# Performance work log

Hardware: AMD Instinct MI355X
Metric: run time of the kernel (lower is better)

The kernel has to match this reference:

```python
"""Hybrid streaming-encoder trunk: DEPTH layers, each
  x += 1/2 * postnorm(SwiGLU(prenorm(x)))                       (macaron FFN #1)
  x += postnorm(W_o( sig(g_A)*P_A(GLU(S5(u))) + sig(g_B)*P_B(ChunkAttn(q,k,v)) ))
  x += 1/2 * postnorm(SwiGLU(prenorm(x)))                       (macaron FFN #2)
where u, q, k, v, g_A, g_B all come from ONE combined input projection of the
prenormed residual stream. All mixing is chunk-causal with CHUNK=64.
Input x: (BATCH, SEQ, D_MODEL) float32. Output: (BATCH, SEQ, D_MODEL).
"""
import math
import jax, jax.numpy as jnp
from jax import lax

D_MODEL = 1024
BATCH = 16
SEQ = 4096
DEPTH = 4

CHUNK = 64
SSM_WIDTH = D_MODEL // 2
SSM_GROUP = 16
SSM_GROUPS = SSM_WIDTH // SSM_GROUP
SSM_STATE = 64
DT_MIN = 1e-3
DT_MAX = 1e-1
ATT_WIDTH = D_MODEL // 2
ATT_HEAD_DIM = 64
ATT_HEADS = ATT_WIDTH // ATT_HEAD_DIM
LEFT_CHUNKS = 8
BAND = (LEFT_CHUNKS + 1) * CHUNK
MAX_REL = 128
N_REL = 2 * MAX_REL + 1
D_FF = ((8 * D_MODEL // 3 + 127) // 128) * 128
IN_WIDTH = SSM_WIDTH + 3 * ATT_WIDTH + 2 * D_MODEL
RMS_EPS = 1e-6
MASK_VALUE = -1e30


def rmsnorm(x, g):
    xf = x.astype(jnp.float32)
    y = xf * lax.rsqrt(jnp.mean(xf * xf, axis=-1, keepdims=True) + RMS_EPS)
    return (y * g.astype(jnp.float32)).astype(x.dtype)


def swiglu(h, w_gate, w_up, w_down):
    return (jax.nn.silu(h @ w_gate) * (h @ w_up)) @ w_down


def s5_scan(u, lam_re, lam_im, log_dt, b_re, b_im, c_re, c_im, d_skip):
    """u: (B,S,SSM_WIDTH). Complex diagonal SSM per group, ZOH discretised.
    lam_*: (G,P); log_dt: (G,); b_*: (G,P,H); c_*: (G,H,P); d_skip: (G,H)."""
    dtype = u.dtype
    bsz, seq, _ = u.shape
    f32 = jnp.float32
    uf = u.astype(f32).reshape(bsz, seq, SSM_GROUPS, SSM_GROUP)
    lr, li = lam_re.astype(f32), lam_im.astype(f32)
    dt = jnp.exp(log_dt.astype(f32))[:, None]
    mag = jnp.exp(lr * dt)
    ang = li * dt
    ab_re, ab_im = mag * jnp.cos(ang), mag * jnp.sin(ang)
    nr, ni = ab_re - 1.0, ab_im
    den = lr * lr + li * li
    f_re = (nr * lr + ni * li) / den
    f_im = (ni * lr - nr * li) / den
    br, bi = b_re.astype(f32), b_im.astype(f32)
    bb_re = f_re[..., None] * br - f_im[..., None] * bi
    bb_im = f_re[..., None] * bi + f_im[..., None] * br
    bu_re = jnp.einsum('bsgh,gph->bsgp', uf, bb_re)
    bu_im = jnp.einsum('bsgh,gph->bsgp', uf, bb_im)
    a_re = jnp.broadcast_to(ab_re, (1, seq, SSM_GROUPS, SSM_STATE))
    a_im = jnp.broadcast_to(ab_im, (1, seq, SSM_GROUPS, SSM_STATE))

    def combine(left, right):
        la_re, la_im, lb_re, lb_im = left
        ra_re, ra_im, rb_re, rb_im = right
        return (ra_re * la_re - ra_im * la_im,
                ra_re * la_im + ra_im * la_re,
                ra_re * lb_re - ra_im * lb_im + rb_re,
                ra_re * lb_im + ra_im * lb_re + rb_im)

    _, _, s_re, s_im = lax.associative_scan(combine, (a_re, a_im, bu_re, bu_im), axis=1)
    y = (jnp.einsum('bsgp,ghp->bsgh', s_re, c_re.astype(f32))
         - jnp.einsum('bsgp,ghp->bsgh', s_im, c_im.astype(f32))
         + d_skip.astype(f32) * uf)
    return y.reshape(bsz, seq, SSM_WIDTH).astype(dtype)


def chunk_attention(q, k, v, rel_bias):
    """q,k,v: (B,S,H,Dh); rel_bias: (H,N_REL). Each chunk attends to itself
    and the previous LEFT_CHUNKS chunks. Returns (B,S,H*Dh)."""
    bsz, seq = q.shape[0], q.shape[1]
    n_chunks = seq // CHUNK
    pad = LEFT_CHUNKS * CHUNK
    kp = jnp.pad(k, ((0, 0), (pad, 0), (0, 0), (0, 0)))
    vp = jnp.pad(v, ((0, 0), (pad, 0), (0, 0), (0, 0)))
    qc = q.reshape(bsz, n_chunks, CHUNK, ATT_HEADS, ATT_HEAD_DIM).transpose(1, 0, 2, 3, 4)
    rel = (jnp.arange(CHUNK)[:, None] + pad) - jnp.arange(BAND)[None, :]
    rel_idx = jnp.clip(rel, -MAX_REL, MAX_REL) + MAX_REL
    bias = rel_bias.astype(jnp.float32)[:, rel_idx]
    scale = ATT_HEAD_DIM ** -0.5

    def one_chunk(args):
        c, q_blk = args
        start = c * CHUNK
        k_band = lax.dynamic_slice_in_dim(kp, start, BAND, axis=1)
        v_band = lax.dynamic_slice_in_dim(vp, start, BAND, axis=1)
        s = jnp.einsum('bqhd,bkhd->bhqk', q_blk, k_band).astype(jnp.float32) * scale + bias
        valid = (start - pad + jnp.arange(BAND)) >= 0
        s = jnp.where(valid, s, MASK_VALUE)
        p = jax.nn.softmax(s, axis=-1).astype(v.dtype)
        return jnp.einsum('bhqk,bkhd->bqhd', p, v_band)

    out = lax.map(one_chunk, (jnp.arange(n_chunks), qc))
    return out.transpose(1, 0, 2, 3, 4).reshape(bsz, seq, ATT_WIDTH)


def hybrid_mixer(h, w_in, lam_re, lam_im, log_dt, b_re, b_im, c_re, c_im, d_skip,
                 w_glu_val, w_glu_gate, w_out_ssm, rel_bias, w_out_att, w_o):
    bsz, seq, _ = h.shape
    proj = h @ w_in
    o1 = SSM_WIDTH
    o2 = o1 + ATT_WIDTH
    o3 = o2 + ATT_WIDTH
    o4 = o3 + ATT_WIDTH
    o5 = o4 + D_MODEL
    u, q, k, v, g_a, g_b = jnp.split(proj, [o1, o2, o3, o4, o5], axis=-1)
    y_a = jax.nn.gelu(s5_scan(u, lam_re, lam_im, log_dt, b_re, b_im, c_re, c_im, d_skip))
    y_a = ((y_a @ w_glu_val) * jax.nn.sigmoid(y_a @ w_glu_gate)) @ w_out_ssm
    hs = (bsz, seq, ATT_HEADS, ATT_HEAD_DIM)
    y_b = chunk_attention(q.reshape(hs), k.reshape(hs), v.reshape(hs), rel_bias) @ w_out_att
    merged = jax.nn.sigmoid(g_a) * y_a + jax.nn.sigmoid(g_b) * y_b
    return merged @ w_o


def setup_inputs(seed: int = 0) -> dict:
    key = jax.random.key(seed)
    ks = jax.random.split(key, 20)
    f32 = jnp.float32
    L, G, P, H = DEPTH, SSM_GROUPS, SSM_STATE, SSM_GROUP

    def nrm(k, shape, scale):
        return jax.random.normal(k, shape, f32) * scale

    x = jax.random.normal(ks[0], (BATCH, SEQ, D_MODEL), f32)
    norm_gains = 1.0 + nrm(ks[1], (L, 6, D_MODEL), 0.05)
    ffn_w_gate = nrm(ks[2], (L, 2, D_MODEL, D_FF), D_MODEL ** -0.5)
    ffn_w_up = nrm(ks[3], (L, 2, D_MODEL, D_FF), D_MODEL ** -0.5)
    ffn_w_down = nrm(ks[4], (L, 2, D_FF, D_MODEL), D_FF ** -0.5)
    w_in = nrm(ks[5], (L, D_MODEL, IN_WIDTH), D_MODEL ** -0.5)
    lam_re = -0.5 + nrm(ks[6], (L, G, P), 0.01)
    lam_im = jnp.pi * jnp.arange(P, dtype=f32) + nrm(ks[7], (L, G, P), 0.01)
    log_dt = math.log(DT_MIN) + jax.random.uniform(ks[8], (L, G), f32) * (math.log(DT_MAX) - math.log(DT_MIN))
    b_re = nrm(ks[9], (L, G, P, H), (2 * H) ** -0.5)
    b_im = nrm(ks[10], (L, G, P, H), (2 * H) ** -0.5)
    c_re = nrm(ks[11], (L, G, H, P), P ** -0.5)
    c_im = nrm(ks[12], (L, G, H, P), P ** -0.5)
    d_skip = nrm(ks[13], (L, G, H), 1.0)
    w_glu_val = nrm(ks[14], (L, SSM_WIDTH, SSM_WIDTH), SSM_WIDTH ** -0.5)
    w_glu_gate = nrm(ks[15], (L, SSM_WIDTH, SSM_WIDTH), SSM_WIDTH ** -0.5)
    w_out_ssm = nrm(ks[16], (L, SSM_WIDTH, D_MODEL), SSM_WIDTH ** -0.5)
    rel_bias = nrm(ks[17], (L, ATT_HEADS, N_REL), 0.1)
    w_out_att = nrm(ks[18], (L, ATT_WIDTH, D_MODEL), ATT_WIDTH ** -0.5)
    w_o = nrm(ks[19], (L, D_MODEL, D_MODEL), D_MODEL ** -0.5)
    return {"x": x, "norm_gains": norm_gains, "ffn_w_gate": ffn_w_gate,
            "ffn_w_up": ffn_w_up, "ffn_w_down": ffn_w_down, "w_in": w_in,
            "lam_re": lam_re, "lam_im": lam_im, "log_dt": log_dt,
            "b_re": b_re, "b_im": b_im, "c_re": c_re, "c_im": c_im,
            "d_skip": d_skip, "w_glu_val": w_glu_val, "w_glu_gate": w_glu_gate,
            "w_out_ssm": w_out_ssm, "rel_bias": rel_bias, "w_out_att": w_out_att,
            "w_o": w_o}


def reference(x, norm_gains, ffn_w_gate, ffn_w_up, ffn_w_down, w_in,
              lam_re, lam_im, log_dt, b_re, b_im, c_re, c_im, d_skip,
              w_glu_val, w_glu_gate, w_out_ssm, rel_bias, w_out_att, w_o):
    for l in range(DEPTH):
        g = norm_gains[l]
        f1 = swiglu(rmsnorm(x, g[0]), ffn_w_gate[l, 0], ffn_w_up[l, 0], ffn_w_down[l, 0])
        x = x + 0.5 * rmsnorm(f1, g[1])
        m = hybrid_mixer(rmsnorm(x, g[2]), w_in[l], lam_re[l], lam_im[l], log_dt[l],
                         b_re[l], b_im[l], c_re[l], c_im[l], d_skip[l],
                         w_glu_val[l], w_glu_gate[l], w_out_ssm[l],
                         rel_bias[l], w_out_att[l], w_o[l])
        x = x + rmsnorm(m, g[3])
        f2 = swiglu(rmsnorm(x, g[4]), ffn_w_gate[l, 1], ffn_w_up[l, 1], ffn_w_down[l, 1])
        x = x + 0.5 * rmsnorm(f2, g[5])
    return x
```

## Files before the change

kernel.hip:

```cpp
#include <hip/hip_runtime.h>
#include <hip/hip_cooperative_groups.h>
#include <cstdio>
#include <cstdint>
namespace cg = cooperative_groups;

#define LAS __attribute__((address_space(3)))
typedef unsigned short bf16_t;
typedef short bf16x8 __attribute__((ext_vector_type(8)));
typedef short s16x4 __attribute__((ext_vector_type(4)));
typedef float f32x4 __attribute__((ext_vector_type(4)));
typedef float f32x2 __attribute__((ext_vector_type(2)));
typedef float f32x16 __attribute__((ext_vector_type(16)));
typedef unsigned u32x4 __attribute__((ext_vector_type(4)));
typedef unsigned u32x2 __attribute__((ext_vector_type(2)));
typedef __bf16 bf2_t __attribute__((ext_vector_type(2)));
#define DI __device__ __forceinline__

constexpr int NTOK = 65536, DM = 1024, FF = 2816, NL = 4, NGRP = 32, SEQ = 4096;
constexpr float RMS_EPS = 1e-6f;
constexpr int NTHREADS = 512, NWAVES = 8;
constexpr int LDS_MAIN = 131072, LDS_BYTES = LDS_MAIN + 16;
#ifndef REP_GEMM
#define REP_GEMM 1
#endif
#ifndef REP_SYNC
#define REP_SYNC 1
#endif
#ifndef REP_EW
#define REP_EW 0
#endif
#ifndef REP_PRO
#define REP_PRO 1
#endif
#ifndef REP_CARRY
#define REP_CARRY 1
#endif
#ifndef REP_BUILD
#define REP_BUILD 1
#endif
#define GSYNC() do { _Pragma("unroll 1") for (int rs_ = 0; rs_ < REP_SYNC; ++rs_) xcd_barrier(xbar, wave); } while (0)
#ifndef REP_ATTN
#define REP_ATTN 1
#endif

constexpr size_t SZ_WGU = (size_t)5632 * 1024 * 2, SZ_WD = (size_t)1024 * 2816 * 2, SZ_WIN = (size_t)4096 * 1024 * 2;
constexpr size_t SZ_WGL = (size_t)1024 * 512 * 2, SZ_WOUT = (size_t)1024 * 1024 * 2, SZ_WO = (size_t)1024 * 1024 * 2;
constexpr size_t OFF_WGU = 0;
constexpr size_t OFF_WD = OFF_WGU + 8 * SZ_WGU;
constexpr size_t OFF_WIN = OFF_WD + 8 * SZ_WD;
constexpr size_t OFF_WGL = OFF_WIN + 4 * SZ_WIN;
constexpr size_t OFF_WOUT = OFF_WGL + 4 * SZ_WGL;
constexpr size_t OFF_WO = OFF_WOUT + 4 * SZ_WOUT;
constexpr size_t SZ_PW1 = (size_t)65 * 64 * 2 * 4;
constexpr size_t SZ_BB1 = (size_t)64 * 16 * 2 * 4;
constexpr size_t SZ_KE1 = (size_t)64 * 256 * 4;
constexpr size_t OFF_PW = OFF_WO + 4 * SZ_WO;
constexpr size_t OFF_BB = OFF_PW + 128 * SZ_PW1;
constexpr size_t OFF_KERN = OFF_BB + 128 * SZ_BB1;
constexpr size_t OFF_W1 = OFF_KERN + 128 * SZ_KE1;
constexpr size_t OFF_W2 = OFF_W1 + (size_t)32 * 256 * 1024 * 2;
constexpr size_t OFF_XN = OFF_W2 + (size_t)32 * 1024 * 1152 * 2;
constexpr size_t OFF_M1 = OFF_XN + (size_t)NTOK * 1024 * 2;
constexpr size_t OFF_SSP = OFF_M1 + (size_t)NTOK * 1024 * 2;
constexpr size_t OFF_OV = OFF_SSP + (size_t)64 * NTOK * 4;
constexpr size_t OFF_H = OFF_OV;
constexpr size_t OFF_U = OFF_OV;
constexpr size_t OFF_Q = OFF_U + (size_t)32 * 1024 * 1152 * 2;
constexpr size_t OFF_K = OFF_Q + (size_t)NTOK * 512 * 2;
constexpr size_t OFF_VT = OFF_K + (size_t)NTOK * 512 * 2;
constexpr size_t OFF_SB = OFF_VT + (size_t)NTOK * 512 * 2;
constexpr size_t OFF_S = OFF_SB + (size_t)NTOK * 1024 * 2;
constexpr size_t OV_MIX = OFF_S + (size_t)32 * 1024 * 128 * 4 - OFF_OV;
constexpr size_t OV_FFN = (size_t)NTOK * 2816 * 2;
constexpr size_t OFF_BAR = OFF_OV + (OV_MIX > OV_FFN ? OV_MIX : OV_FFN);
constexpr size_t BAR_BYTES = 16384;
constexpr size_t WS_END = OFF_BAR + BAR_BYTES;

DI const char* uni_ptr(const char* p) { const unsigned long long v = (unsigned long long)p; const unsigned lo = __builtin_amdgcn_readfirstlane((unsigned)v), hi = __builtin_amdgcn_readfirstlane((unsigned)(v >> 32)); return (const char*)(((unsigned long long)hi << 32) | lo); }
DI int opaque_tid(int wave_s) { int t = wave_s * 64 + (int)__builtin_amdgcn_mbcnt_hi(~0u, __builtin_amdgcn_mbcnt_lo(~0u, 0u)); asm volatile("" : "+v"(t)); return t; }
DI unsigned pk2(float a, float b) { f32x2 v = {a, b}; bf2_t r = __builtin_convertvector(v, bf2_t); return __builtin_bit_cast(unsigned, r); }
DI float bflo(unsigned u) { return __uint_as_float(u << 16); }
DI float bfhi(unsigned u) { return __uint_as_float(u & 0xffff0000u); }
DI float shx(float v, int lane, int o) { return __int_as_float(__builtin_amdgcn_ds_bpermute((lane ^ o) << 2, __float_as_int(v))); }
DI float wave_sum(float v, int lane) {
#pragma unroll
    for (int o = 1; o < 64; o <<= 1) v += shx(v, lane, o);
    return v;
}
DI float fsigmoid(float x) { return __builtin_amdgcn_rcpf(1.f + __expf(-x)); }
DI float fsilu(float x) { return x * fsigmoid(x); }
DI float fgelu_tanh(float x) { return x * fsigmoid(1.5957691216f * (x + 0.044715f * x * x * x)); }
DI u32x4 pack8(const f32x4 a, const f32x4 b) { u32x4 w; w.x = pk2(a[0], a[1]); w.y = pk2(a[2], a[3]); w.z = pk2(b[0], b[1]); w.w = pk2(b[2], b[3]); return w; }
DI void unpack8(const u32x4 w, f32x4& a, f32x4& b) { a = (f32x4){bflo(w.x), bfhi(w.x), bflo(w.y), bfhi(w.y)}; b = (f32x4){bflo(w.z), bfhi(w.z), bflo(w.w), bfhi(w.w)}; }


#define XB_TMO      128
#define XB_XCNT(j)  (256  + 64 * (j))
#define XB_XSUB(j)  (1280 + 64 * (j))
#define XB_XGEN(j)  (2304 + 64 * (j))
#define XB_TOP      3328
#define XB_TOPGEN   3392
#define XCD_BAR_WORDS 3456
#define XB_SPIN_CAP (1u << 20)
DI unsigned xb_ld(unsigned* p)              { return __hip_atomic_load(p, __ATOMIC_RELAXED, __HIP_MEMORY_SCOPE_AGENT); }
DI unsigned xb_add(unsigned* p, unsigned v) { return __hip_atomic_fetch_add(p, v, __ATOMIC_RELAXED, __HIP_MEMORY_SCOPE_AGENT); }
DI unsigned xb_xcc_id() { return (unsigned)__builtin_amdgcn_s_getreg((3 << 11) | 20) & 0xFu; }
#define XB_SPIN(cond, bar) do { unsigned _sp = 0; while (cond) { __builtin_amdgcn_s_sleep(1); \
    if ((++_sp & 255u) == 0u) { if (xb_ld(&(bar)[XB_TMO])) break; if (_sp > XB_SPIN_CAP) { atomicAdd(&(bar)[XB_TMO], 1u); break; } } } } while (0)
struct XcdBarrier { unsigned* bar; unsigned x; volatile LAS unsigned* st; };
DI void xcd_barrier_complete(unsigned* bar, unsigned x, unsigned& nloc, unsigned& nx) {
    const unsigned G = gridDim.x;
    unsigned sum, cnt, mine, sp = 0u;
    for (;;) {
        sum = 0u; cnt = 0u; mine = 0u;
#pragma unroll
        for (unsigned j = 0; j < 16; ++j) { const unsigned c = xb_ld(&bar[XB_XCNT(j)]); sum += c; cnt += (c > 0u) ? 1u : 0u; mine = (j == x) ? c : mine; }
        if (sum == G) break;
        __builtin_amdgcn_s_sleep(1);
        if ((++sp & 255u) == 0u) { if (xb_ld(&bar[XB_TMO])) break; if (sp > XB_SPIN_CAP) { atomicAdd(&bar[XB_TMO], 1u); break; } }
    }
    nloc = mine > 0u ? mine : 1u; nx = cnt > 0u ? cnt : 1u;
}
DI void xcd_barrier(const XcdBarrier& b, int wave_s) {
    asm volatile("s_waitcnt vmcnt(0)" ::: "memory");
    __syncthreads();
    if (opaque_tid(wave_s) == 0) {
        unsigned* bar = b.bar;
        __builtin_amdgcn_s_waitcnt(0);
        unsigned nloc = b.st[0], nx = b.st[1];
        if (nloc == 0u) { xcd_barrier_complete(bar, b.x, nloc, nx); b.st[0] = nloc; b.st[1] = nx; }
        const unsigned old = xb_add(&bar[XB_XSUB(b.x)], 1u);
        const unsigned gen = old / nloc;
        if (old + 1u == (gen + 1u) * nloc) {
            __builtin_amdgcn_fence(__ATOMIC_RELEASE, "agent");
            asm volatile("s_waitcnt vmcnt(0)" ::: "memory");
            const unsigned og = xb_add(&bar[XB_TOP], 1u);
            const unsigned tg = og / nx;
            if (og + 1u == (tg + 1u) * nx) xb_add(&bar[XB_TOPGEN], 1u);
            else XB_SPIN(xb_ld(&bar[XB_TOPGEN]) == tg, bar);
            __builtin_amdgcn_fence(__ATOMIC_ACQUIRE, "agent");
            xb_add(&bar[XB_XGEN(b.x)], 1u);
            asm volatile("s_waitcnt vmcnt(0)" ::: "memory");
        } else {
            XB_SPIN(xb_ld(&bar[XB_XGEN(b.x)]) == gen, bar);
            __builtin_amdgcn_fence(__ATOMIC_ACQUIRE, "agent");
            asm volatile("s_waitcnt vmcnt(0)" ::: "memory");
        }
    }
    __syncthreads();
}

namespace pg8 {
constexpr int BM = 256, BK = 64, HALF = 128, HTB = HALF * BK * 2, STAGE_BYTES = 8 * HTB, NXCD = 8, WGM = 8;
DI int lds_byte(int r, int c) { const int st = (r >> 4) * 2 + (c >> 5), rr = r & 15, cc = c & 31, ob = rr * 64 + cc * 2; return st * 1024 + (ob ^ (((ob >> 9) & 1) << 5)); }
DI void stage_rc(int b, int& R, int& C) { const int st = b / 1024, sb = b % 1024, swz = sb ^ (((sb >> 9) & 1) << 5); R = (st >> 1) * 16 + swz / 64; C = (st & 1) * 32 + (swz % 64) / 2; }
DI int perm32(int rho) { const int n = rho >> 4, i = rho & 15; return 8 * (i >> 2) + 4 * n + (i & 3); }

struct Unit { int pm, pn, pb; };
struct Gemm { const char* A; const char* B; int lda, ldb; size_t a_pm, a_pb, b_pn, b_pb; int nt0, ntstep; };
struct Order {
    int nM, nN, nB, nwg, G, c, mode;
    DI void init(int nM_, int nN_, int nB_, int mode_, int G_, int c_) { nM = nM_; nN = nN_; nB = nB_; mode = mode_; nwg = nM * nN * nB; G = G_; c = c_; }
    DI bool next(int i, Unit& u) const {
        const long L = (long)i * G + c; if (L >= nwg) return false;
        if (mode == 0) {
            int wgid = (int)L; { const int q = nwg / NXCD, r = nwg % NXCD, xcd = wgid % NXCD, off = wgid / NXCD; wgid = (xcd < r ? xcd * (q + 1) : r * (q + 1) + (xcd - r) * q) + off; }
            const int nig = WGM * nN, gid = wgid / nig, fm = gid * WGM, gsz = (nM - fm) < WGM ? (nM - fm) : WGM;
            u.pm = fm + ((wgid % nig) % gsz); u.pn = (wgid % nig) / gsz; u.pb = 0;
        } else {
            const int per = nM * nN, l = (int)L; u.pb = l / per; const int rem = l % per; u.pm = rem / nN; int pn = rem % nN;
            if (mode == 2 && (i & 1)) pn = nN - 1 - pn;
            u.pn = pn;
        }
        u.pm = __builtin_amdgcn_readfirstlane(u.pm); u.pn = __builtin_amdgcn_readfirstlane(u.pn); u.pb = __builtin_amdgcn_readfirstlane(u.pb);
        return true;
    }
};

template <class Epi>
DI void gemm_phase(LAS unsigned char* lds, const Gemm g, const Order& S, const Epi& E, int wave_s) {
    const int tid = opaque_tid(wave_s);
    const int wid = __builtin_amdgcn_readfirstlane(tid >> 6), lane = tid & 63, wr = wid >> 2, wc = wid & 3, fr = lane & 15, fq = lane >> 4;
    unsigned voffA[2], voffB[2];
#pragma unroll
    for (int i = 0; i < 2; ++i) { int R, C; stage_rc(tid * 16 + i * 8192, R, C); const int Rb = (R & ~31) + perm32(R & 31);
        voffA[i] = (unsigned)(R * g.lda + C) * 2u; voffB[i] = (unsigned)(Rb * g.ldb + C) * 2u; }
    const size_t kstep = (size_t)(BK * 2);
    const size_t hstepA = (size_t)HALF * g.lda * 2, hstepB = (size_t)HALF * g.ldb * 2;
    const unsigned ldsw = (unsigned)wid * 1024u;
    const int aoff = lds_byte(wr * 64 + fr, fq * 8), boff = lds_byte(wc * 32 + fr, fq * 8);
#define PG8_SA(b, h) (((b) * 2 + (h)) * HTB)
#define PG8_SB(b, h) ((4 + (b) * 2 + (h)) * HTB)
#define PG8_STAGE(bufoff, gbase, voff) do { _Pragma("unroll") for (int _i = 0; _i < 2; ++_i) \
        __builtin_amdgcn_global_load_lds((const unsigned*)((const char*)(gbase) + (voff)[_i]), (LAS unsigned*)(lds + (bufoff) + ldsw + _i * 8192), 16, 0, 0); } while (0)
#define PG8_LDA(dst, b, h) do { _Pragma("unroll") for (int m = 0; m < 4; ++m) _Pragma("unroll") for (int k = 0; k < 2; ++k) dst[m][k] = *(const LAS bf16x8*)(lds + PG8_SA(b, h) + aoff + m * 2048 + k * 1024); } while (0)
#define PG8_LDB(dst, b, h) do { _Pragma("unroll") for (int n = 0; n < 2; ++n) _Pragma("unroll") for (int k = 0; k < 2; ++k) dst[n][k] = *(const LAS bf16x8*)(lds + PG8_SB(b, h) + boff + n * 2048 + k * 1024); } while (0)
#define PG8_MMA(ai, bj, At, Bt) do { __builtin_amdgcn_s_setprio(1); _Pragma("unroll") for (int m = 0; m < 4; ++m) _Pragma("unroll") for (int n = 0; n < 2; ++n) _Pragma("unroll") for (int k = 0; k < 2; ++k) \
        acc[ai][bj][m][n] = __builtin_amdgcn_mfma_f32_16x16x32_bf16(Bt[n][k], At[m][k], acc[ai][bj][m][n], 0, 0, 0); __builtin_amdgcn_s_setprio(0); } while (0)
#define PG8_WAIT_V(n) asm volatile("s_waitcnt vmcnt(" #n ")" ::: "memory")
#define PG8_WAIT_L(n) asm volatile("s_waitcnt lgkmcnt(" #n ")" ::: "memory")
#define PG8_BAR __builtin_amdgcn_s_barrier()
#define PG8_SCHED __builtin_amdgcn_sched_barrier(0)
    Unit cur, nxt; int ui = 0;
    if (!S.next(0, cur)) return;
    f32x4 acc[2][2][4][2];
#pragma unroll
    for (int a = 0; a < 2; ++a)
#pragma unroll
        for (int b = 0; b < 2; ++b)
#pragma unroll
            for (int m = 0; m < 4; ++m)
#pragma unroll
                for (int n = 0; n < 2; ++n) acc[a][b][m][n] = (f32x4){0.f, 0.f, 0.f, 0.f};
    bf16x8 At[4][2], B0[2][2], B1[2][2];
    const char* cA = uni_ptr(g.A + (size_t)cur.pb * g.a_pb + (size_t)cur.pm * g.a_pm);
    const char* cB = uni_ptr(g.B + (size_t)cur.pb * g.b_pb + (size_t)cur.pn * g.b_pn);
    PG8_STAGE(PG8_SB(0, 0), cB, voffB); PG8_STAGE(PG8_SB(0, 1), cB + hstepB, voffB); PG8_STAGE(PG8_SA(0, 0), cA, voffA); PG8_STAGE(PG8_SA(0, 1), cA + hstepA, voffA);
    if (wr == 1) PG8_BAR;
    PG8_WAIT_V(2); PG8_BAR;
    PG8_STAGE(PG8_SB(1, 0), cB + kstep, voffB); PG8_STAGE(PG8_SA(1, 0), cA + kstep, voffA); PG8_STAGE(PG8_SB(1, 1), cB + hstepB + kstep, voffB);
    PG8_WAIT_V(6); PG8_BAR;
    for (;;) {
        const bool has_next = S.next(ui + 1, nxt);
        const char* nA = uni_ptr(has_next ? g.A + (size_t)nxt.pb * g.a_pb + (size_t)nxt.pm * g.a_pm : cA);
        const char* nB = uni_ptr(has_next ? g.B + (size_t)nxt.pb * g.b_pb + (size_t)nxt.pn * g.b_pn : cB);
        const int nt = g.nt0 + g.ntstep * cur.pn;
        for (int t = 0; t < nt; t += 2) {
            const bool last = (t == nt - 2);
            if constexpr (Epi::HAS_MID) { if (t == Epi::TMID) E.mid(acc, cur, wr, wc, fr, fq); }
            const char* a1 = cA + (size_t)(t + 1) * kstep;
            const char* a2 = last ? nA : cA + (size_t)(t + 2) * kstep; const char* b2 = last ? nB : cB + (size_t)(t + 2) * kstep;
            const char* a3 = a2 + kstep; const char* b3 = b2 + kstep;
            PG8_LDB(B0, 0, 0); PG8_LDB(B1, 0, 1); PG8_SCHED; PG8_LDA(At, 0, 0); PG8_STAGE(PG8_SA(1, 1), a1 + hstepA, voffA);
            PG8_WAIT_V(8); PG8_WAIT_L(0); PG8_BAR; PG8_MMA(0, 0, At, B0); PG8_MMA(0, 1, At, B1); PG8_BAR; PG8_SCHED;
            PG8_LDA(At, 0, 1); PG8_STAGE(PG8_SB(0, 0), b2, voffB); PG8_STAGE(PG8_SB(0, 1), b2 + hstepB, voffB); PG8_STAGE(PG8_SA(0, 0), a2, voffA);
            PG8_WAIT_V(8); PG8_WAIT_L(0); PG8_BAR; PG8_MMA(1, 0, At, B0); PG8_MMA(1, 1, At, B1); PG8_BAR; PG8_SCHED;
            PG8_LDB(B0, 1, 0); PG8_LDB(B1, 1, 1); PG8_SCHED; PG8_LDA(At, 1, 0); PG8_STAGE(PG8_SA(0, 1), a2 + hstepA, voffA);
            PG8_WAIT_V(8); PG8_WAIT_L(0); PG8_BAR; PG8_MMA(0, 0, At, B0); PG8_MMA(0, 1, At, B1); PG8_BAR; PG8_SCHED;
            PG8_LDA(At, 1, 1); PG8_STAGE(PG8_SB(1, 0), b3, voffB); PG8_STAGE(PG8_SB(1, 1), b3 + hstepB, voffB); PG8_STAGE(PG8_SA(1, 0), a3, voffA);
            PG8_WAIT_V(8); PG8_WAIT_L(0); PG8_BAR; PG8_MMA(1, 0, At, B0); PG8_MMA(1, 1, At, B1); PG8_BAR; PG8_SCHED;
        }
        if (wr == 0) PG8_BAR;
        E(acc, cur, wr, wc, fr, fq);
        if (!has_next) break;
#pragma unroll
        for (int a = 0; a < 2; ++a)
#pragma unroll
            for (int b = 0; b < 2; ++b)
#pragma unroll
                for (int m = 0; m < 4; ++m)
#pragma unroll
                    for (int n = 0; n < 2; ++n) acc[a][b][m][n] = (f32x4){0.f, 0.f, 0.f, 0.f};
        cur = nxt; cA = nA; cB = nB; ++ui;
        if (wr == 1) PG8_BAR;
    }
    PG8_WAIT_V(0);
    PG8_BAR;
#undef PG8_SA
#undef PG8_SB
#undef PG8_STAGE
#undef PG8_LDA
#undef PG8_LDB
#undef PG8_MMA
#undef PG8_WAIT_V
#undef PG8_WAIT_L
#undef PG8_BAR
#undef PG8_SCHED
}
}
using pg8::Unit;
typedef f32x4 AccT[2][2][4][2];

template <int ACT> struct EpiGated {
    static constexpr bool HAS_MID = false; static constexpr int TMID = -1;
    bf16_t* O; int ldc;
    DI void mid(AccT&, const Unit&, int, int, int, int) const {}
    DI void operator()(const AccT& acc, const Unit& u, int wr, int wc, int fr, int fq) const {
        const int row0 = u.pm * 256 + wr * 64 + fr, col0 = u.pn * 128 + wc * 32 + 8 * fq;
#pragma unroll
        for (int ai = 0; ai < 2; ++ai)
#pragma unroll
            for (int m = 0; m < 4; ++m) {
                f32x4 o[2];
#pragma unroll
                for (int n = 0; n < 2; ++n)
#pragma unroll
                    for (int e = 0; e < 4; ++e) { const float a = acc[ai][0][m][n][e], b = acc[ai][1][m][n][e]; o[n][e] = ACT == 0 ? fsilu(a) * b : a * fsigmoid(b); }
                *(u32x4*)(O + (size_t)(row0 + ai * 128 + m * 16) * ldc + col0) = pack8(o[0], o[1]);
            }
    }
};
struct EpiDown {
    static constexpr bool HAS_MID = false; static constexpr int TMID = -1;
    bf16_t* O; float* ssp;
    DI void mid(AccT&, const Unit&, int, int, int, int) const {}
    DI void operator()(const AccT& acc, const Unit& u, int wr, int wc, int fr, int fq) const {
        const int row0 = u.pm * 256 + wr * 64 + fr, col0 = u.pn * 256 + wc * 32 + 8 * fq;
#pragma unroll
        for (int ai = 0; ai < 2; ++ai)
#pragma unroll
            for (int m = 0; m < 4; ++m) {
                const int row = row0 + ai * 128 + m * 16; float ss = 0.f;
#pragma unroll
                for (int bj = 0; bj < 2; ++bj) {
                    const f32x4 v0 = acc[ai][bj][m][0], v1 = acc[ai][bj][m][1];
                    ss += (v0[0] * v0[0] + v0[1] * v0[1]) + (v0[2] * v0[2] + v0[3] * v0[3]) + (v1[0] * v1[0] + v1[1] * v1[1]) + (v1[2] * v1[2] + v1[3] * v1[3]);
                    *(u32x4*)(O + (size_t)row * 1024 + col0 + bj * 128) = pack8(v0, v1);
                }
                ssp[(size_t)(u.pn * 16 + wc * 4 + fq) * NTOK + row] = ss;
            }
    }
};
struct EpiWin {
    static constexpr bool HAS_MID = false; static constexpr int TMID = -1;
    bf16_t *U, *Q, *K, *VT, *R, *SB;
    DI void mid(AccT&, const Unit&, int, int, int, int) const {}
    DI void operator()(const AccT& acc, const Unit& u, int wr, int wc, int fr, int fq) const {
        const int row0 = u.pm * 256 + wr * 64 + fr, pn = u.pn;
        if (pn < 2) {
#pragma unroll
            for (int ai = 0; ai < 2; ++ai)
#pragma unroll
                for (int m = 0; m < 4; ++m) { const int row = row0 + ai * 128 + m * 16, bc = row >> 6, j = row & 63;
#pragma unroll
                    for (int bj = 0; bj < 2; ++bj) { const int c = pn * 256 + bj * 128 + wc * 32 + 8 * fq, gi = c >> 4, h0 = c & 15;
                        *(u32x4*)(U + ((size_t)gi * 1024 + bc) * 1152 + 128 + j * 16 + h0) = pack8(acc[ai][bj][m][0], acc[ai][bj][m][1]); } }
        } else if (pn < 6) {
            bf16_t* O = pn < 4 ? Q : K; const int cb = (pn & 1) * 256 + wc * 32 + 8 * fq;
#pragma unroll
            for (int ai = 0; ai < 2; ++ai)
#pragma unroll
                for (int m = 0; m < 4; ++m) { const int row = row0 + ai * 128 + m * 16;
#pragma unroll
                    for (int bj = 0; bj < 2; ++bj) *(u32x4*)(O + (size_t)row * 512 + cb + bj * 128) = pack8(acc[ai][bj][m][0], acc[ai][bj][m][1]); }
        } else if (pn < 8) {
#pragma unroll
            for (int ai = 0; ai < 2; ++ai)
#pragma unroll
                for (int m = 0; m < 4; ++m) { const int row = row0 + ai * 128 + m * 16, b = row >> 12, s = row & 4095;
#pragma unroll
                    for (int bj = 0; bj < 2; ++bj) { const int c = (pn - 6) * 256 + bj * 128 + wc * 32 + 8 * fq, hd = c >> 6, d0 = c & 63;
                        bf16_t* o = VT + (((size_t)b * 8 + hd) * 64 + d0) * 4096 + s;
                        const u32x4 w = pack8(acc[ai][bj][m][0], acc[ai][bj][m][1]);
                        o[0 * 4096] = (bf16_t)(w.x & 0xffff); o[1 * 4096] = (bf16_t)(w.x >> 16); o[2 * 4096] = (bf16_t)(w.y & 0xffff); o[3 * 4096] = (bf16_t)(w.y >> 16);
                        o[4 * 4096] = (bf16_t)(w.z & 0xffff); o[5 * 4096] = (bf16_t)(w.z >> 16); o[6 * 4096] = (bf16_t)(w.w & 0xffff); o[7 * 4096] = (bf16_t)(w.w >> 16); } }
        } else {
            const int cb = (pn - 8) * 128 + wc * 32 + 8 * fq;
#pragma unroll
            for (int ai = 0; ai < 2; ++ai)
#pragma unroll
                for (int m = 0; m < 4; ++m) { const int row = row0 + ai * 128 + m * 16; f32x4 r[2], sb[2];
#pragma unroll
                    for (int n = 0; n < 2; ++n)
#pragma unroll
                        for (int e = 0; e < 4; ++e) { const float sa = fsigmoid(acc[ai][0][m][n][e]), sbv = fsigmoid(acc[ai][1][m][n][e]); sb[n][e] = sbv; r[n][e] = sa / sbv; }
                    *(u32x4*)(R + (size_t)row * 1024 + cb) = pack8(r[0], r[1]);
                    *(u32x4*)(SB + (size_t)row * 1024 + cb) = pack8(sb[0], sb[1]); }
        }
    }
};
struct EpiS {
    static constexpr bool HAS_MID = false; static constexpr int TMID = -1;
    float* S;
    DI void mid(AccT&, const Unit&, int, int, int, int) const {}
    DI void operator()(const AccT& acc, const Unit& u, int wr, int wc, int fr, int fq) const {
        const int row0 = u.pm * 256 + wr * 64 + fr, col0 = wc * 32 + 8 * fq;
#pragma unroll
        for (int ai = 0; ai < 2; ++ai)
#pragma unroll
            for (int m = 0; m < 4; ++m) { float* o = S + ((size_t)u.pb * 1024 + row0 + ai * 128 + m * 16) * 128 + col0;
                *(f32x4*)o = acc[ai][0][m][0]; *(f32x4*)(o + 4) = acc[ai][0][m][1]; }
    }
};
struct EpiY {
    static constexpr bool HAS_MID = false; static constexpr int TMID = -1;
    bf16_t* YA;
    DI void mid(AccT&, const Unit&, int, int, int, int) const {}
    DI void operator()(const AccT& acc, const Unit& u, int wr, int wc, int fr, int fq) const {
        const int row0 = u.pm * 256 + wr * 64 + fr;
#pragma unroll
        for (int ai = 0; ai < 2; ++ai)
#pragma unroll
            for (int m = 0; m < 4; ++m) { const int row = row0 + ai * 128 + m * 16;
#pragma unroll
                for (int bj = 0; bj < 2; ++bj) { const int c = u.pn * 256 + bj * 128 + wc * 32 + 8 * fq, t = c >> 4, h0 = c & 15; f32x4 o[2];
#pragma unroll
                    for (int n = 0; n < 2; ++n)
#pragma unroll
                        for (int e = 0; e < 4; ++e) o[n][e] = fgelu_tanh(acc[ai][bj][m][n][e]);
                    *(u32x4*)(YA + ((size_t)row * 64 + t) * 512 + u.pb * 16 + h0) = pack8(o[0], o[1]); } }
    }
};
struct EpiMerge {
    static constexpr bool HAS_MID = true; static constexpr int TMID = 8;
    const bf16_t *R, *SB; bf16_t* O; int wave_s;
    DI void scale(AccT& acc, const Unit& u, int, int, int, int, const bf16_t* P) const {
        const int t_ = opaque_tid(wave_s), wid = __builtin_amdgcn_readfirstlane(t_ >> 6), ln = t_ & 63, wr = wid >> 2, wc = wid & 3, fr = ln & 15, fq = ln >> 4;
        const int row0 = u.pm * 256 + wr * 64 + fr, col0 = u.pn * 256 + wc * 32 + 8 * fq;
#pragma unroll
        for (int ai = 0; ai < 2; ++ai)
#pragma unroll
            for (int m = 0; m < 4; ++m)
#pragma unroll
                for (int bj = 0; bj < 2; ++bj) { const u32x4 w = *(const u32x4*)(P + (size_t)(row0 + ai * 128 + m * 16) * 1024 + col0 + bj * 128); f32x4 a, b; unpack8(w, a, b);
                    acc[ai][bj][m][0] *= a; acc[ai][bj][m][1] *= b; }
    }
    DI void mid(AccT& acc, const Unit& u, int wr, int wc, int fr, int fq) const { scale(acc, u, wr, wc, fr, fq, R); }
    DI void operator()(AccT& acc, const Unit& u, int wr, int wc, int fr, int fq) const {
        scale(acc, u, wr, wc, fr, fq, SB);
        const int row0 = u.pm * 256 + wr * 64 + fr, col0 = u.pn * 256 + wc * 32 + 8 * fq;
#pragma unroll
        for (int ai = 0; ai < 2; ++ai)
#pragma unroll
            for (int m = 0; m < 4; ++m)
#pragma unroll
                for (int bj = 0; bj < 2; ++bj) *(u32x4*)(O + (size_t)(row0 + ai * 128 + m * 16) * 1024 + col0 + bj * 128) = pack8(acc[ai][bj][m][0], acc[ai][bj][m][1]);
    }
};

struct Params { const float* in[20]; float* out; unsigned char* ws; };
enum { I_X = 0, I_GAINS, I_WGATE, I_WUP, I_WDOWN, I_WIN, I_LRE, I_LIM, I_LOGDT, I_BRE, I_BIM, I_CRE, I_CIM, I_DSKIP, I_GLUV, I_GLUG, I_OSSM, I_RELB, I_OATT, I_WO };

DI int map_row(int map, int n) {
    if (map == 0) return n;
    if (map == 1) return 256 * (n >> 7) + (n & 127);
    if (map == 2) return 256 * (n >> 7) + 128 + (n & 127);
    if (n < 2048) return n;
    if (n < 3072) { const int j = n - 2048; return 2048 + 256 * (j >> 7) + (j & 127); }
    const int j = n - 3072; return 2048 + 256 * (j >> 7) + 128 + (j & 127);
}
DI void cvt_item(const float* W, int K, int N, bf16_t* WT, int ldk, int koff, int map, LAS float* scr, int item, int lane) {
    const int nblk = N / 32, kb = item / nblk, nb = item % nblk, k0 = 64 * kb, n0 = 32 * nb;
    const float sc = (map == 3 && n0 >= 512 && n0 < 1024) ? 0.125f : 1.f;
#pragma unroll 8
    for (int i = 0; i < 32; ++i) { const int kk = 2 * i + (lane >> 5); scr[kk * 33 + (lane & 31)] = W[(size_t)(k0 + kk) * N + n0 + (lane & 31)] * sc; }
    asm volatile("s_waitcnt lgkmcnt(0)" ::: "memory");
    const int c = lane & 7;
#pragma unroll
    for (int j = 0; j < 4; ++j) { const int n = (lane >> 3) + 8 * j; const LAS float* s = scr + (8 * c) * 33 + n;
        u32x4 o; o.x = pk2(s[0 * 33], s[1 * 33]); o.y = pk2(s[2 * 33], s[3 * 33]); o.z = pk2(s[4 * 33], s[5 * 33]); o.w = pk2(s[6 * 33], s[7 * 33]);
        *(u32x4*)(WT + (size_t)map_row(map, n0 + n) * ldk + koff + k0 + 8 * c) = o; }
    asm volatile("s_waitcnt lgkmcnt(0)" ::: "memory");
}
DI void cvt_matrix(const float* W, int K, int N, bf16_t* WT, int ldk, int koff, int map, LAS float* scr, int gw, int NGW, int lane) {
    const int nitems = (K / 64) * (N / 32);
    for (int it = gw; it < nitems; it += NGW) cvt_item(W, K, N, WT, ldk, koff, map, scr, it, lane);
}

DI void s5_tables(const Params& P, LAS unsigned char* lds, int lg) {
    LAS float* pw = (LAS float*)lds;
    LAS float* bb = pw + 65 * 64 * 2;
    LAS float* cc = bb + 64 * 16 * 2;
    LAS float* ff = cc + 16 * 64 * 2;
    const int tid = threadIdx.x;
    unsigned char* ws = P.ws;
    float* gPW = (float*)(ws + OFF_PW + (size_t)lg * SZ_PW1);
    float* gBB = (float*)(ws + OFF_BB + (size_t)lg * SZ_BB1);
    float* gKE = (float*)(ws + OFF_KERN + (size_t)lg * SZ_KE1);
    const double dt = exp((double)P.in[I_LOGDT][lg]);
    const float* lre = P.in[I_LRE] + (size_t)lg * 64; const float* lim = P.in[I_LIM] + (size_t)lg * 64;
    for (int idx = tid; idx < 65 * 64; idx += NTHREADS) {
        const int tau = idx >> 6, p = idx & 63;
        const double lr = lre[p], li = lim[p];
        const float mag = __expf((float)(lr * dt * tau));
        double rev = li * dt * tau * 0.15915494309189535; rev -= rint(rev);
        const float cs = __builtin_amdgcn_cosf((float)rev), sn = __builtin_amdgcn_sinf((float)rev);
        const float re = mag * cs, im = mag * sn;
        pw[idx * 2] = re; pw[idx * 2 + 1] = im; gPW[idx * 2] = re; gPW[idx * 2 + 1] = im;
        if (tau == 1) {
            const double nr = (double)re - 1.0, ni = im, den = lr * lr + li * li;
            ff[p * 2] = (float)((nr * lr + ni * li) / den); ff[p * 2 + 1] = (float)((ni * lr - nr * li) / den);
        }
    }
    __syncthreads();
    const float* bre = P.in[I_BRE] + (size_t)lg * 1024; const float* bim = P.in[I_BIM] + (size_t)lg * 1024;
    const float* cre = P.in[I_CRE] + (size_t)lg * 1024; const float* cim = P.in[I_CIM] + (size_t)lg * 1024;
    for (int idx = tid; idx < 1024; idx += NTHREADS) {
        const int p = idx >> 4;
        const float fr_ = ff[p * 2], fi_ = ff[p * 2 + 1], br = bre[idx], bi = bim[idx];
        const float re = fr_ * br - fi_ * bi, im = fr_ * bi + fi_ * br;
        bb[idx * 2] = re; bb[idx * 2 + 1] = im; gBB[idx * 2] = re; gBB[idx * 2 + 1] = im;
        cc[idx * 2] = cre[idx]; cc[idx * 2 + 1] = cim[idx];
    }
    __syncthreads();
    const float* dsk = P.in[I_DSKIP] + (size_t)lg * 16;
    for (int pair = tid; pair < 1024; pair += NTHREADS) {
        const int tau = pair >> 4, h = pair & 15;
        float a[16];
#pragma unroll
        for (int j = 0; j < 16; ++j) a[j] = 0.f;
        for (int p = 0; p < 64; ++p) {
            const float cr = cc[(h * 64 + p) * 2], ci = cc[(h * 64 + p) * 2 + 1], pr = pw[(tau * 64 + p) * 2], pi = pw[(tau * 64 + p) * 2 + 1];
            const float xr = cr * pr - ci * pi, xi = cr * pi + ci * pr;
#pragma unroll
            for (int j = 0; j < 16; ++j) a[j] += xr * bb[(p * 16 + j) * 2] - xi * bb[(p * 16 + j) * 2 + 1];
        }
        const float dv = dsk[h];
#pragma unroll
        for (int j = 0; j < 16; ++j) gKE[(size_t)pair * 16 + j] = a[j] + ((tau == 0 && j == h) ? dv : 0.f);
    }
    __syncthreads();
}

DI void build_w12(const Params& P, int l, int wave_s) {
    unsigned char* ws = P.ws;
    const float* gPW = (const float*)(ws + OFF_PW) + (size_t)l * 32 * (65 * 64 * 2);
    const float* gBB = (const float*)(ws + OFF_BB) + (size_t)l * 32 * (64 * 16 * 2);
    const float* gKE = (const float*)(ws + OFF_KERN) + (size_t)l * 32 * (64 * 256);
    bf16_t* W1 = (bf16_t*)(ws + OFF_W1); bf16_t* W2 = (bf16_t*)(ws + OFF_W2);
    const int gt = blockIdx.x * NTHREADS + opaque_tid(wave_s), NT = gridDim.x * NTHREADS;
    for (int it = gt; it < 32 * 256 * 128; it += NT) {
        const int kk = it & 127, n = (it >> 7) & 255, g = it >> 15;
        float v[8];
        if (n >= 128) {
#pragma unroll
            for (int e = 0; e < 8; ++e) v[e] = 0.f;
        } else {
            const int p = n & 63, im = n >> 6, j = kk >> 1, h0 = (kk & 1) * 8;
            const float* pwp = gPW + ((size_t)g * 65 + (63 - j)) * 128 + p * 2; const float pr = pwp[0], pi = pwp[1];
            const float* bp = gBB + ((size_t)g * 64 + p) * 32 + h0 * 2;
#pragma unroll
            for (int e = 0; e < 8; ++e) { const float br = bp[e * 2], bi = bp[e * 2 + 1]; v[e] = im ? (pr * bi + pi * br) : (pr * br - pi * bi); }
        }
        u32x4 o; o.x = pk2(v[0], v[1]); o.y = pk2(v[2], v[3]); o.z = pk2(v[4], v[5]); o.w = pk2(v[6], v[7]);
        *(u32x4*)(W1 + (size_t)it * 8) = o;
    }
    const float* cre = P.in[I_CRE] + (size_t)l * 32 * 1024; const float* cim = P.in[I_CIM] + (size_t)l * 32 * 1024;
    for (int it = gt; it < 32 * 1024 * 144; it += NT) {
        const int kk = it % 144, n = (it / 144) & 1023, g = it / (144 * 1024), t = n >> 4, h = n & 15;
        float v[8];
        if (kk < 16) {
            const int im = kk >> 3, p0 = (kk & 7) * 8;
            const float* pwp = gPW + ((size_t)g * 65 + (t + 1)) * 128 + p0 * 2;
            const float* crp = cre + ((size_t)g * 16 + h) * 64 + p0; const float* cip = cim + ((size_t)g * 16 + h) * 64 + p0;
#pragma unroll
            for (int e = 0; e < 8; ++e) { const float cr = crp[e], ci = cip[e], pr = pwp[e * 2], pi = pwp[e * 2 + 1]; v[e] = im ? -(cr * pi + ci * pr) : (cr * pr - ci * pi); }
        } else {
            const int j = (kk - 16) >> 1, h0 = ((kk - 16) & 1) * 8;
            if (j <= t) { const float* kp = gKE + (((size_t)g * 64 + (t - j)) * 16 + h) * 16 + h0;
#pragma unroll
                for (int e = 0; e < 8; ++e) v[e] = kp[e];
            } else {
#pragma unroll
                for (int e = 0; e < 8; ++e) v[e] = 0.f;
            }
        }
        u32x4 o; o.x = pk2(v[0], v[1]); o.y = pk2(v[2], v[3]); o.z = pk2(v[4], v[5]); o.w = pk2(v[6], v[7]);
        *(u32x4*)(W2 + (size_t)it * 8) = o;
    }
}

DI void ew_phase(const Params& P, const float* src, bool has_m, float coef, const float* gpost, const float* gpre, int wave_s) {
    const int tid_ = opaque_tid(wave_s), lane = tid_ & 63, wave = __builtin_amdgcn_readfirstlane(tid_ >> 6);
    unsigned char* ws = P.ws; float* xres = P.out;
    const bf16_t* M1 = (const bf16_t*)(ws + OFF_M1); const float* ssp = (const float*)(ws + OFF_SSP); bf16_t* XN = (bf16_t*)(ws + OFF_XN);
    const int gw = blockIdx.x * NWAVES + wave, NGW = gridDim.x * NWAVES;
    for (int row = gw; row < NTOK; row += NGW) {
        f32x4 v[4];
#pragma unroll
        for (int j = 0; j < 4; ++j) v[j] = *(const f32x4*)(src + (size_t)row * 1024 + j * 256 + lane * 4);
        if (has_m) {
            const float sv = ssp[(size_t)lane * NTOK + row];
            const float rstd = __builtin_amdgcn_rsqf(wave_sum(sv, lane) * (1.f / 1024.f) + RMS_EPS) * coef;
#pragma unroll
            for (int j = 0; j < 4; ++j) {
                const u32x2 w = *(const u32x2*)(M1 + (size_t)row * 1024 + j * 256 + lane * 4);
                const f32x4 gp = *(const f32x4*)(gpost + j * 256 + lane * 4);
                const f32x4 mv = {bflo(w.x), bfhi(w.x), bflo(w.y), bfhi(w.y)};
                v[j] += gp * mv * rstd;
            }
        }
#pragma unroll
        for (int j = 0; j < 4; ++j) *(f32x4*)(xres + (size_t)row * 1024 + j * 256 + lane * 4) = v[j];
        if (gpre) {
            float ss = 0.f;
#pragma unroll
            for (int j = 0; j < 4; ++j) ss += (v[j][0] * v[j][0] + v[j][1] * v[j][1]) + (v[j][2] * v[j][2] + v[j][3] * v[j][3]);
            const float rstd2 = __builtin_amdgcn_rsqf(wave_sum(ss, lane) * (1.f / 1024.f) + RMS_EPS);
#pragma unroll
            for (int j = 0; j < 4; ++j) { const f32x4 gq = *(const f32x4*)(gpre + j * 256 + lane * 4); const f32x4 o = v[j] * gq * rstd2;
                u32x2 w; w.x = pk2(o[0], o[1]); w.y = pk2(o[2], o[3]);
                *(u32x2*)(XN + (size_t)row * 1024 + j * 256 + lane * 4) = w; }
        }
    }
}

DI void carry_phase(const Params& P, int l, int wave_s) {
    const int tid_ = opaque_tid(wave_s), lane = tid_ & 63, wave = __builtin_amdgcn_readfirstlane(tid_ >> 6);
    unsigned char* ws = P.ws;
    const float* gPW = (const float*)(ws + OFF_PW) + (size_t)l * 32 * (65 * 64 * 2);
    const float* S = (const float*)(ws + OFF_S); bf16_t* U = (bf16_t*)(ws + OFF_U);
    const int gw = blockIdx.x * NWAVES + wave, NGW = gridDim.x * NWAVES;
    for (int task = gw; task < 512; task += NGW) {
        const int g = task >> 4, b = task & 15, p = lane;
        const float ar = gPW[((size_t)g * 65 + 64) * 128 + p * 2], ai = gPW[((size_t)g * 65 + 64) * 128 + p * 2 + 1];
        float xr = 0.f, xi = 0.f;
        const float* sp = S + ((size_t)g * 1024 + b * 64) * 128; bf16_t* up = U + ((size_t)g * 1024 + b * 64) * 1152;
#pragma unroll 8
        for (int c = 0; c < 64; ++c) {
            up[(size_t)c * 1152 + p] = (bf16_t)(pk2(xr, 0.f) & 0xffff); up[(size_t)c * 1152 + 64 + p] = (bf16_t)(pk2(xi, 0.f) & 0xffff);
            const float sr = sp[c * 128 + p], si = sp[c * 128 + 64 + p];
            const float nr = ar * xr - ai * xi + sr, ni = ar * xi + ai * xr + si;
            xr = nr; xi = ni;
        }
    }
}

DI int crow(int reg, int h) { return (reg & 3) + 8 * (reg >> 2) + 4 * h; }
#define MFMA32(a, b, c) __builtin_amdgcn_mfma_f32_32x32x16_bf16((a), (b), (c), 0, 0, 0)
DI bf16x8 pack_step(const f32x16& x, int s) {
    u32x4 p; p.x = pk2(x[8 * s], x[8 * s + 1]); p.y = pk2(x[8 * s + 2], x[8 * s + 3]); p.z = pk2(x[8 * s + 4], x[8 * s + 5]); p.w = pk2(x[8 * s + 6], x[8 * s + 7]);
    return __builtin_bit_cast(bf16x8, p);
}
DI void attn_phase(const Params& P, int l, LAS unsigned char* lds, int wave_s) {
    const int tid_ = opaque_tid(wave_s), lane = tid_ & 63, wave = __builtin_amdgcn_readfirstlane(tid_ >> 6);
    unsigned char* ws = P.ws;
    const bf16_t* Q = (const bf16_t*)(ws + OFF_Q); const bf16_t* K = (const bf16_t*)(ws + OFF_K); const bf16_t* VT = (const bf16_t*)(ws + OFF_VT);
    bf16_t* ZA = (bf16_t*)(ws + OFF_XN);
    LAS float* bt = (LAS float*)lds;
    LAS unsigned char* kbuf = lds + 8448;
    LAS unsigned char* vbuf = kbuf + 2 * 9216;
    const float* relb = P.in[I_RELB] + (size_t)l * 8 * 257;
    for (int i = tid_; i < 8 * 257; i += NTHREADS) bt[i] = relb[i];
    __syncthreads();
    const int n = lane & 31, gq = lane >> 5;
    const int ci = wave >> 1, qh = wave & 1;
    const int lr = tid_ >> 3, lsg = tid_ & 7;
    for (int it = blockIdx.x; it < 2048; it += gridDim.x) {
        const int y = it >> 4, cg4 = ((it & 15) + (it >> 8)) & 15, hd = y & 7, b = y >> 3;
        const int c0 = cg4 * 4, cc = c0 + ci;
        const int ktlo = c0 > 8 ? c0 - 8 : 0, kthi = c0 + 3;
        const size_t tok0 = (size_t)b * SEQ + cc * 64 + qh * 32;
        bf16x8 Qf[4];
        { const bf16_t* qp = Q + (tok0 + n) * 512 + hd * 64 + gq * 8;
#pragma unroll
          for (int ks = 0; ks < 4; ++ks) Qf[ks] = *(const bf16x8*)(qp + ks * 16); }
        f32x16 O0, O1;
#pragma unroll
        for (int i = 0; i < 16; ++i) { O0[i] = 0.f; O1[i] = 0.f; }
        float mrun = -1e30f, lrun = 0.f;
        const LAS float* bth = bt + hd * 257;
        const bf16_t* kgp = K + ((size_t)b * SEQ + lr) * 512 + hd * 64 + lsg * 8;
        const bf16_t* vgp = VT + (((size_t)b * 8 + hd) * 64 + lr) * SEQ + lsg * 8;
        u32x4 kreg = *(const u32x4*)(kgp + (size_t)ktlo * 64 * 512), vreg = *(const u32x4*)(vgp + ktlo * 64);
        for (int kt = ktlo; kt <= kthi; ++kt) {
            const int buf = (kt - ktlo) & 1;
            LAS unsigned char* kb = kbuf + buf * 9216; LAS unsigned char* vb = vbuf + buf * 8704;
            *(LAS u32x4*)(kb + lr * 144 + lsg * 16) = kreg;
            { u32x2 a; a.x = vreg.x; a.y = vreg.y; u32x2 c; c.x = vreg.z; c.y = vreg.w;
              *(LAS u32x2*)(vb + lr * 136 + lsg * 16) = a; *(LAS u32x2*)(vb + lr * 136 + lsg * 16 + 8) = c; }
            __syncthreads();
            if (kt < kthi) { kreg = *(const u32x4*)(kgp + (size_t)(kt + 1) * 64 * 512); vreg = *(const u32x4*)(vgp + (kt + 1) * 64); }
            if (kt + 8 >= cc && kt <= cc) {
                f32x16 s0, s1;
#pragma unroll
                for (int i = 0; i < 16; ++i) { s0[i] = 0.f; s1[i] = 0.f; }
#pragma unroll
                for (int ks = 0; ks < 4; ++ks) {
                    const bf16x8 k0 = *(const LAS bf16x8*)(kb + n * 144 + ks * 32 + gq * 16), k1 = *(const LAS bf16x8*)(kb + (32 + n) * 144 + ks * 32 + gq * 16);
                    s0 = MFMA32(k0, Qf[ks], s0); s1 = MFMA32(k1, Qf[ks], s1);
                }
                const int delta = cc - kt;
                if (delta >= 3) { const float cb = bth[256];
#pragma unroll
                    for (int i = 0; i < 16; ++i) { s0[i] += cb; s1[i] += cb; }
                } else { const int base = 64 * delta + qh * 32 + n + 128;
#pragma unroll
                    for (int i = 0; i < 16; ++i) { const int key = crow(i, gq); int i0 = base - key, i1 = base - key - 32;
                        i0 = i0 > 256 ? 256 : i0; i1 = i1 > 256 ? 256 : i1; i0 = i0 < 0 ? 0 : i0; i1 = i1 < 0 ? 0 : i1;
                        s0[i] += bth[i0]; s1[i] += bth[i1]; }
                }
                float mx = s0[0];
#pragma unroll
                for (int i = 1; i < 16; ++i) mx = fmaxf(mx, s0[i]);
#pragma unroll
                for (int i = 0; i < 16; ++i) mx = fmaxf(mx, s1[i]);
                mx = fmaxf(mx, shx(mx, lane, 32));
                const float mnew = fmaxf(mrun, mx), alpha = __expf(mrun - mnew); mrun = mnew;
                float ps = 0.f;
#pragma unroll
                for (int i = 0; i < 16; ++i) { s0[i] = __expf(s0[i] - mnew); s1[i] = __expf(s1[i] - mnew); ps += s0[i] + s1[i]; }
                lrun = lrun * alpha + ps;
#pragma unroll
                for (int i = 0; i < 16; ++i) { O0[i] *= alpha; O1[i] *= alpha; }
#pragma unroll
                for (int kg = 0; kg < 2; ++kg)
#pragma unroll
                    for (int s = 0; s < 2; ++s) {
                        const bf16x8 Pf = pack_step(kg == 0 ? s0 : s1, s);
                        const LAS unsigned char* v0 = vb + n * 136 + 64 * kg + 32 * s + 8 * gq;
                        const s16x4 lo0 = *(const LAS s16x4*)(v0), hi0 = *(const LAS s16x4*)(v0 + 16);
                        const s16x4 lo1 = *(const LAS s16x4*)(v0 + 32 * 136), hi1 = *(const LAS s16x4*)(v0 + 32 * 136 + 16);
                        const bf16x8 V0 = __builtin_shufflevector(lo0, hi0, 0, 1, 2, 3, 4, 5, 6, 7), V1 = __builtin_shufflevector(lo1, hi1, 0, 1, 2, 3, 4, 5, 6, 7);
                        O0 = MFMA32(V0, Pf, O0); O1 = MFMA32(V1, Pf, O1);
                    }
            }
        }
        lrun += shx(lrun, lane, 32);
        const float inv = 1.f / lrun;
        bf16_t* op = ZA + (tok0 + n) * 1024 + 512 + hd * 64 + gq * 4;
#pragma unroll
        for (int g4 = 0; g4 < 4; ++g4) {
            u32x2 w0, w1;
            w0.x = pk2(O0[4 * g4] * inv, O0[4 * g4 + 1] * inv); w0.y = pk2(O0[4 * g4 + 2] * inv, O0[4 * g4 + 3] * inv);
            w1.x = pk2(O1[4 * g4] * inv, O1[4 * g4 + 1] * inv); w1.y = pk2(O1[4 * g4 + 2] * inv, O1[4 * g4 + 3] * inv);
            *(u32x2*)(op + 8 * g4) = w0; *(u32x2*)(op + 32 + 8 * g4) = w1;
        }
        __syncthreads();
    }
}

__global__ void __launch_bounds__(NTHREADS, 2) mk_fwd(Params P) {
    extern __shared__ __attribute__((aligned(16))) unsigned char lds_raw[];
    LAS unsigned char* lds = (LAS unsigned char*)lds_raw;
    cg::grid_group grid = cg::this_grid();
    const int tid = threadIdx.x, lane = tid & 63, wave = __builtin_amdgcn_readfirstlane(tid >> 6);
    const int G = gridDim.x, bx = blockIdx.x;
    unsigned char* ws = P.ws;
    const int gw = bx * NWAVES + wave, NGW = G * NWAVES;
    volatile LAS unsigned* xst = (volatile LAS unsigned*)(lds + LDS_MAIN);
    if (tid == 0) { xst[0] = 0u; xst[1] = 0u; }
    __syncthreads();
    XcdBarrier xbar; xbar.bar = (unsigned*)(ws + OFF_BAR); xbar.x = xb_xcc_id(); xbar.st = xst;
    if (tid == 0) (void)xb_add(&xbar.bar[XB_XCNT(xbar.x)], 1u);

    {
        _Pragma("unroll 1") for (int rp_ = 0; rp_ < REP_PRO; ++rp_) {
        for (int lg = bx; lg < 128; lg += G) s5_tables(P, lds, lg);
        __syncthreads();
        LAS float* scr = (LAS float*)(lds + wave * 8704);
        for (int l = 0; l < NL; ++l) {
            for (int f = 0; f < 2; ++f) {
                bf16_t* wgu = (bf16_t*)(ws + OFF_WGU + (size_t)(l * 2 + f) * SZ_WGU);
                cvt_matrix(P.in[I_WGATE] + (size_t)(l * 2 + f) * 1024 * 2816, 1024, 2816, wgu, 1024, 0, 1, scr, gw, NGW, lane);
                cvt_matrix(P.in[I_WUP] + (size_t)(l * 2 + f) * 1024 * 2816, 1024, 2816, wgu, 1024, 0, 2, scr, gw, NGW, lane);
                cvt_matrix(P.in[I_WDOWN] + (size_t)(l * 2 + f) * 2816 * 1024, 2816, 1024, (bf16_t*)(ws + OFF_WD + (size_t)(l * 2 + f) * SZ_WD), 2816, 0, 0, scr, gw, NGW, lane);
            }
            cvt_matrix(P.in[I_WIN] + (size_t)l * 1024 * 4096, 1024, 4096, (bf16_t*)(ws + OFF_WIN + (size_t)l * SZ_WIN), 1024, 0, 3, scr, gw, NGW, lane);
            bf16_t* wgl = (bf16_t*)(ws + OFF_WGL + (size_t)l * SZ_WGL);
            cvt_matrix(P.in[I_GLUV] + (size_t)l * 512 * 512, 512, 512, wgl, 512, 0, 1, scr, gw, NGW, lane);
            cvt_matrix(P.in[I_GLUG] + (size_t)l * 512 * 512, 512, 512, wgl, 512, 0, 2, scr, gw, NGW, lane);
            bf16_t* wout = (bf16_t*)(ws + OFF_WOUT + (size_t)l * SZ_WOUT);
            cvt_matrix(P.in[I_OSSM] + (size_t)l * 512 * 1024, 512, 1024, wout, 1024, 0, 0, scr, gw, NGW, lane);
            cvt_matrix(P.in[I_OATT] + (size_t)l * 512 * 1024, 512, 1024, wout, 1024, 512, 0, scr, gw, NGW, lane);
            cvt_matrix(P.in[I_WO] + (size_t)l * 1024 * 1024, 1024, 1024, (bf16_t*)(ws + OFF_WO + (size_t)l * SZ_WO), 1024, 0, 0, scr, gw, NGW, lane);
        }
        }
        ew_phase(P, P.in[I_X], false, 0.f, nullptr, P.in[I_GAINS], wave);
        __syncthreads();
    }
    grid.sync();

    for (int step = 0; step < 12; ++step) {
        const int l = step / 3, s = step % 3;
        unsigned char* ws = P.ws; asm volatile("" : "+s"(ws));
        pg8::Gemm gfin;
        if (s != 1) {
            const int f = s >> 1;
            pg8::Gemm g{(const char*)(ws + OFF_XN), (const char*)(ws + OFF_WGU + (size_t)(l * 2 + f) * SZ_WGU), 1024, 1024, (size_t)256 * 1024 * 2, 0, (size_t)256 * 1024 * 2, 0, 16, 0};
            pg8::Order S; S.init(256, 22, 1, 0, G, bx);
            EpiGated<0> E{(bf16_t*)(ws + OFF_H), 2816};
            _Pragma("unroll 1") for (int rep_ = 0; rep_ < REP_GEMM; ++rep_) pg8::gemm_phase(lds, g, S, E, wave);
            GSYNC();
            gfin = pg8::Gemm{(const char*)(ws + OFF_H), (const char*)(ws + OFF_WD + (size_t)(l * 2 + f) * SZ_WD), 2816, 2816, (size_t)256 * 2816 * 2, 0, (size_t)256 * 2816 * 2, 0, 44, 0};
        } else {
            {
                pg8::Gemm g{(const char*)(ws + OFF_XN), (const char*)(ws + OFF_WIN + (size_t)l * SZ_WIN), 1024, 1024, (size_t)256 * 1024 * 2, 0, (size_t)256 * 1024 * 2, 0, 16, 0};
                pg8::Order S; S.init(256, 16, 1, 0, G, bx);
                EpiWin E{(bf16_t*)(ws + OFF_U), (bf16_t*)(ws + OFF_Q), (bf16_t*)(ws + OFF_K), (bf16_t*)(ws + OFF_VT), (bf16_t*)(ws + OFF_M1), (bf16_t*)(ws + OFF_SB)};
                _Pragma("unroll 1") for (int rep_ = 0; rep_ < REP_GEMM; ++rep_) pg8::gemm_phase(lds, g, S, E, wave);
            }
            GSYNC();
            {
                pg8::Gemm g{(const char*)(ws + OFF_U) + 256, (const char*)(ws + OFF_W1), 1152, 1024, (size_t)256 * 1152 * 2, (size_t)1024 * 1152 * 2, 0, (size_t)256 * 1024 * 2, 16, 0};
                pg8::Order S; S.init(4, 1, 32, 1, G, bx);
                EpiS E{(float*)(ws + OFF_S)};
                _Pragma("unroll 1") for (int rep_ = 0; rep_ < REP_GEMM; ++rep_) pg8::gemm_phase(lds, g, S, E, wave);
                __syncthreads();
                _Pragma("unroll 1") for (int rep_ = 0; rep_ < REP_ATTN; ++rep_) attn_phase(P, l, lds, wave);
            }
            GSYNC();
            _Pragma("unroll 1") for (int rc_ = 0; rc_ < REP_CARRY; ++rc_) carry_phase(P, l, wave);
            GSYNC();
            {
                pg8::Gemm g{(const char*)(ws + OFF_U), (const char*)(ws + OFF_W2), 1152, 1152, (size_t)256 * 1152 * 2, (size_t)1024 * 1152 * 2, (size_t)256 * 1152 * 2, (size_t)1024 * 1152 * 2, 6, 4};
                pg8::Order S; S.init(4, 4, 32, 2, G, bx);
                EpiY E{(bf16_t*)(ws + OFF_Q)};
                _Pragma("unroll 1") for (int rep_ = 0; rep_ < REP_GEMM; ++rep_) pg8::gemm_phase(lds, g, S, E, wave);
            }
            GSYNC();
            {
                pg8::Gemm g{(const char*)(ws + OFF_Q), (const char*)(ws + OFF_WGL + (size_t)l * SZ_WGL), 512, 512, (size_t)256 * 512 * 2, 0, (size_t)256 * 512 * 2, 0, 8, 0};
                pg8::Order S; S.init(256, 4, 1, 0, G, bx);
                EpiGated<1> E{(bf16_t*)(ws + OFF_XN), 1024};
                _Pragma("unroll 1") for (int rep_ = 0; rep_ < REP_GEMM; ++rep_) pg8::gemm_phase(lds, g, S, E, wave);
            }
            GSYNC();
            {
                pg8::Gemm g{(const char*)(ws + OFF_XN), (const char*)(ws + OFF_WOUT + (size_t)l * SZ_WOUT), 1024, 1024, (size_t)256 * 1024 * 2, 0, (size_t)256 * 1024 * 2, 0, 16, 0};
                pg8::Order S; S.init(256, 4, 1, 0, G, bx);
                EpiMerge E{(const bf16_t*)(ws + OFF_M1), (const bf16_t*)(ws + OFF_SB), (bf16_t*)(ws + OFF_K), wave};
                _Pragma("unroll 1") for (int rep_ = 0; rep_ < REP_GEMM; ++rep_) pg8::gemm_phase(lds, g, S, E, wave);
            }
            GSYNC();
            gfin = pg8::Gemm{(const char*)(ws + OFF_K), (const char*)(ws + OFF_WO + (size_t)l * SZ_WO), 1024, 1024, (size_t)256 * 1024 * 2, 0, (size_t)256 * 1024 * 2, 0, 16, 0};
        }
        {
            pg8::Order S; S.init(256, 4, 1, 0, G, bx);
            EpiDown E{(bf16_t*)(ws + OFF_M1), (float*)(ws + OFF_SSP)};
            _Pragma("unroll 1") for (int rep_ = 0; rep_ < REP_GEMM; ++rep_) pg8::gemm_phase(lds, gfin, S, E, wave);
        }
        GSYNC();
        {
            const float* gains = P.in[I_GAINS];
            ew_phase(P, P.out, true, s == 1 ? 1.f : 0.5f, gains + (size_t)(2 * step + 1) * 1024, step == 11 ? nullptr : gains + (size_t)(2 * step + 2) * 1024, wave);
            _Pragma("unroll 1") for (int re_ = 0; re_ < REP_EW; ++re_) ew_phase(P, P.out, false, 0.f, nullptr, step == 11 ? nullptr : gains + (size_t)(2 * step + 2) * 1024, wave);
            if (s == 0) { _Pragma("unroll 1") for (int rb_ = 0; rb_ < REP_BUILD; ++rb_) build_w12(P, l, wave); }
        }
        if (step != 11) GSYNC();
    }
}

extern "C" void kernel_launch(void* const* d_in, const int* in_sizes, int n_in, void* d_out, int out_size, void* d_ws, size_t ws_size, hipStream_t stream) {
    static int grid = 0;
    if (grid == 0) {
        if (n_in != 20 || out_size != NTOK * DM || ws_size < WS_END) { fprintf(stderr, "kernel_launch: unexpected shapes: n_in %d out %d ws %zu (need %zu)\n", n_in, out_size, ws_size, (size_t)WS_END); grid = -1; return; }
        int dev = 0, cus = 0, per_cu = 0;
        hipGetDevice(&dev);
        hipDeviceGetAttribute(&cus, hipDeviceAttributeMultiprocessorCount, dev);
        if (hipFuncSetAttribute((const void*)mk_fwd, hipFuncAttributeMaxDynamicSharedMemorySize, LDS_BYTES) != hipSuccess) { fprintf(stderr, "kernel_launch: hipFuncSetAttribute failed\n"); grid = -1; return; }
        if (hipOccupancyMaxActiveBlocksPerMultiprocessor(&per_cu, (const void*)mk_fwd, NTHREADS, LDS_BYTES) != hipSuccess || per_cu < 1) { fprintf(stderr, "kernel_launch: occupancy query failed (%d)\n", per_cu); per_cu = 1; }
        (void)hipGetLastError();
        grid = cus * per_cu;
    }
    if (grid < 0) return;
    if (hipMemsetAsync((char*)d_ws + OFF_BAR, 0, BAR_BYTES, stream) != hipSuccess) { fprintf(stderr, "kernel_launch: memset failed\n"); return; }
    Params p{};
    for (int i = 0; i < 20; ++i) p.in[i] = (const float*)d_in[i];
    p.out = (float*)d_out; p.ws = (unsigned char*)d_ws;
    void* args[] = {&p};
    hipError_t e = hipLaunchCooperativeKernel((const void*)mk_fwd, dim3(grid), dim3(NTHREADS), args, LDS_BYTES, stream);
    if (e != hipSuccess) fprintf(stderr, "cooperative launch failed: %s (grid %d)\n", hipGetErrorString(e), grid);
}
```

Before: 15.18 ms.

## Keep residual in bf16, fold norm gains into weights, unroll attention double buffer

The residual stream is now stored as bf16 in the XN buffer instead of fp32 in the output. Per-row rms scales go to a small RS array, and the prenorm gains are folded into the converted FFN and input-projection weights, so the per-row scale is applied in the GEMM epilogues. The goal is to halve elementwise-phase traffic and drop a separate normalized copy. Attention prefetches two key tiles ahead through a macro-unrolled double buffer, and weight conversion becomes one flat work-item loop. Keeping the residual in bf16 across all layers risks accuracy loss, and the output buffer is reused as scratch.

```diff
diff --git a/kernel.hip b/kernel.hip
--- a/kernel.hip
+++ b/kernel.hip
@@ -62,7 +62,8 @@
 constexpr size_t OFF_XN = OFF_W2 + (size_t)32 * 1024 * 1152 * 2;
 constexpr size_t OFF_M1 = OFF_XN + (size_t)NTOK * 1024 * 2;
 constexpr size_t OFF_SSP = OFF_M1 + (size_t)NTOK * 1024 * 2;
-constexpr size_t OFF_OV = OFF_SSP + (size_t)64 * NTOK * 4;
+constexpr size_t OFF_RS = OFF_SSP + (size_t)64 * NTOK * 4;
+constexpr size_t OFF_OV = OFF_RS + (size_t)NTOK * 4;
 constexpr size_t OFF_H = OFF_OV;
 constexpr size_t OFF_U = OFF_OV;
 constexpr size_t OFF_Q = OFF_U + (size_t)32 * 1024 * 1152 * 2;
@@ -273,7 +274,7 @@
 
 template <int ACT> struct EpiGated {
     static constexpr bool HAS_MID = false; static constexpr int TMID = -1;
-    bf16_t* O; int ldc;
+    bf16_t* O; int ldc; const float* rs;
     DI void mid(AccT&, const Unit&, int, int, int, int) const {}
     DI void operator()(const AccT& acc, const Unit& u, int wr, int wc, int fr, int fq) const {
         const int row0 = u.pm * 256 + wr * 64 + fr, col0 = u.pn * 128 + wc * 32 + 8 * fq;
@@ -281,11 +282,11 @@
         for (int ai = 0; ai < 2; ++ai)
 #pragma unroll
             for (int m = 0; m < 4; ++m) {
-                f32x4 o[2];
+                f32x4 o[2]; const float rv = rs ? rs[row0 + ai * 128 + m * 16] : 1.f;
 #pragma unroll
                 for (int n = 0; n < 2; ++n)
 #pragma unroll
-                    for (int e = 0; e < 4; ++e) { const float a = acc[ai][0][m][n][e], b = acc[ai][1][m][n][e]; o[n][e] = ACT == 0 ? fsilu(a) * b : a * fsigmoid(b); }
+                    for (int e = 0; e < 4; ++e) { const float a = acc[ai][0][m][n][e] * rv, b = acc[ai][1][m][n][e] * rv; o[n][e] = ACT == 0 ? fsilu(a) * b : a * fsigmoid(b); }
                 *(u32x4*)(O + (size_t)(row0 + ai * 128 + m * 16) * ldc + col0) = pack8(o[0], o[1]);
             }
     }
@@ -313,10 +314,16 @@
 };
 struct EpiWin {
     static constexpr bool HAS_MID = false; static constexpr int TMID = -1;
-    bf16_t *U, *Q, *K, *VT, *R, *SB;
+    bf16_t *U, *Q, *K, *VT, *R, *SB; const float* rs;
     DI void mid(AccT&, const Unit&, int, int, int, int) const {}
-    DI void operator()(const AccT& acc, const Unit& u, int wr, int wc, int fr, int fq) const {
+    DI void operator()(AccT& acc, const Unit& u, int wr, int wc, int fr, int fq) const {
         const int row0 = u.pm * 256 + wr * 64 + fr, pn = u.pn;
+#pragma unroll
+        for (int ai = 0; ai < 2; ++ai)
+#pragma unroll
+            for (int m = 0; m < 4; ++m) { const float rv = rs[row0 + ai * 128 + m * 16];
+#pragma unroll
+                for (int bj = 0; bj < 2; ++bj) { acc[ai][bj][m][0] *= rv; acc[ai][bj][m][1] *= rv; } }
         if (pn < 2) {
 #pragma unroll
             for (int ai = 0; ai < 2; ++ai)
@@ -429,11 +436,11 @@
     if (n < 3072) { const int j = n - 2048; return 2048 + 256 * (j >> 7) + (j & 127); }
     const int j = n - 3072; return 2048 + 256 * (j >> 7) + 128 + (j & 127);
 }
-DI void cvt_item(const float* W, int K, int N, bf16_t* WT, int ldk, int koff, int map, LAS float* scr, int item, int lane) {
+DI void cvt_item(const float* W, int K, int N, bf16_t* WT, int ldk, int koff, int map, LAS float* scr, int item, int lane, const float* gk = nullptr) {
     const int nblk = N / 32, kb = item / nblk, nb = item % nblk, k0 = 64 * kb, n0 = 32 * nb;
     const float sc = (map == 3 && n0 >= 512 && n0 < 1024) ? 0.125f : 1.f;
-#pragma unroll 8
-    for (int i = 0; i < 32; ++i) { const int kk = 2 * i + (lane >> 5); scr[kk * 33 + (lane & 31)] = W[(size_t)(k0 + kk) * N + n0 + (lane & 31)] * sc; }
+#pragma unroll
+    for (int i = 0; i < 32; ++i) { const int kk = 2 * i + (lane >> 5); scr[kk * 33 + (lane & 31)] = W[(size_t)(k0 + kk) * N + n0 + (lane & 31)] * (gk ? sc * gk[k0 + kk] : sc); }
     asm volatile("s_waitcnt lgkmcnt(0)" ::: "memory");
     const int c = lane & 7;
 #pragma unroll
@@ -550,37 +557,49 @@
     }
 }
 
-DI void ew_phase(const Params& P, const float* src, bool has_m, float coef, const float* gpost, const float* gpre, int wave_s) {
+DI void ew_phase(const Params& P, bool first, bool last, float coef, const float* gpost, int wave_s) {
     const int tid_ = opaque_tid(wave_s), lane = tid_ & 63, wave = __builtin_amdgcn_readfirstlane(tid_ >> 6);
-    unsigned char* ws = P.ws; float* xres = P.out;
-    const bf16_t* M1 = (const bf16_t*)(ws + OFF_M1); const float* ssp = (const float*)(ws + OFF_SSP); bf16_t* XN = (bf16_t*)(ws + OFF_XN);
+    unsigned char* ws = P.ws;
+    const bf16_t* M1 = (const bf16_t*)(ws + OFF_M1); const float* ssp = (const float*)(ws + OFF_SSP); bf16_t* XB = (bf16_t*)(ws + OFF_XN); float* RS = (float*)(ws + OFF_RS);
+    const float* xin = P.in[I_X];
     const int gw = blockIdx.x * NWAVES + wave, NGW = gridDim.x * NWAVES;
-    for (int row = gw; row < NTOK; row += NGW) {
-        f32x4 v[4];
-#pragma unroll
-        for (int j = 0; j < 4; ++j) v[j] = *(const f32x4*)(src + (size_t)row * 1024 + j * 256 + lane * 4);
-        if (has_m) {
-            const float sv = ssp[(size_t)lane * NTOK + row];
-            const float rstd = __builtin_amdgcn_rsqf(wave_sum(sv, lane) * (1.f / 1024.f) + RMS_EPS) * coef;
-#pragma unroll
-            for (int j = 0; j < 4; ++j) {
-                const u32x2 w = *(const u32x2*)(M1 + (size_t)row * 1024 + j * 256 + lane * 4);
-                const f32x4 gp = *(const f32x4*)(gpost + j * 256 + lane * 4);
-                const f32x4 mv = {bflo(w.x), bfhi(w.x), bflo(w.y), bfhi(w.y)};
-                v[j] += gp * mv * rstd;
-            }
-        }
-#pragma unroll
-        for (int j = 0; j < 4; ++j) *(f32x4*)(xres + (size_t)row * 1024 + j * 256 + lane * 4) = v[j];
-        if (gpre) {
-            float ss = 0.f;
-#pragma unroll
-            for (int j = 0; j < 4; ++j) ss += (v[j][0] * v[j][0] + v[j][1] * v[j][1]) + (v[j][2] * v[j][2] + v[j][3] * v[j][3]);
-            const float rstd2 = __builtin_amdgcn_rsqf(wave_sum(ss, lane) * (1.f / 1024.f) + RMS_EPS);
-#pragma unroll
-            for (int j = 0; j < 4; ++j) { const f32x4 gq = *(const f32x4*)(gpre + j * 256 + lane * 4); const f32x4 o = v[j] * gq * rstd2;
-                u32x2 w; w.x = pk2(o[0], o[1]); w.y = pk2(o[2], o[3]);
-                *(u32x2*)(XN + (size_t)row * 1024 + j * 256 + lane * 4) = w; }
+    const int rpw = (NTOK / 4 + NGW - 1) / NGW * 4;
+    const int rbeg = gw * rpw, rend = (rbeg + rpw) < NTOK ? (rbeg + rpw) : NTOK;
+    for (int r0 = rbeg; r0 < rend; r0 += 4) {
+        f32x4 ssv = {0.f, 0.f, 0.f, 0.f};
+        if (!first) ssv = *(const f32x4*)(ssp + (size_t)lane * NTOK + r0);
+#pragma unroll
+        for (int q = 0; q < 4; ++q) {
+            const int row = r0 + q;
+            f32x4 v[4];
+            if (first) {
+#pragma unroll
+                for (int j = 0; j < 4; ++j) v[j] = *(const f32x4*)(xin + (size_t)row * 1024 + j * 256 + lane * 4);
+            } else {
+                const float rstd = __builtin_amdgcn_rsqf(wave_sum(ssv[q], lane) * (1.f / 1024.f) + RMS_EPS) * coef;
+#pragma unroll
+                for (int j = 0; j < 4; ++j) {
+                    const u32x2 xw = *(const u32x2*)(XB + (size_t)row * 1024 + j * 256 + lane * 4);
+                    const u32x2 w = *(const u32x2*)(M1 + (size_t)row * 1024 + j * 256 + lane * 4);
+                    const f32x4 gp = *(const f32x4*)(gpost + j * 256 + lane * 4);
+                    const f32x4 xv = {bflo(xw.x), bfhi(xw.x), bflo(xw.y), bfhi(xw.y)};
+                    const f32x4 mv = {bflo(w.x), bfhi(w.x), bflo(w.y), bfhi(w.y)};
+                    v[j] = xv + gp * mv * rstd;
+                }
+            }
+            if (last) {
+#pragma unroll
+                for (int j = 0; j < 4; ++j) *(f32x4*)(P.out + (size_t)row * 1024 + j * 256 + lane * 4) = v[j];
+            } else {
+                float ss = 0.f;
+#pragma unroll
+                for (int j = 0; j < 4; ++j) ss += (v[j][0] * v[j][0] + v[j][1] * v[j][1]) + (v[j][2] * v[j][2] + v[j][3] * v[j][3]);
+                const float rstd2 = __builtin_amdgcn_rsqf(wave_sum(ss, lane) * (1.f / 1024.f) + RMS_EPS);
+                if (lane == 0) RS[row] = rstd2;
+#pragma unroll
+                for (int j = 0; j < 4; ++j) { u32x2 w; w.x = pk2(v[j][0], v[j][1]); w.y = pk2(v[j][2], v[j][3]);
+                    *(u32x2*)(XB + (size_t)row * 1024 + j * 256 + lane * 4) = w; }
+            }
         }
     }
 }
@@ -612,11 +631,62 @@
     u32x4 p; p.x = pk2(x[8 * s], x[8 * s + 1]); p.y = pk2(x[8 * s + 2], x[8 * s + 3]); p.z = pk2(x[8 * s + 4], x[8 * s + 5]); p.w = pk2(x[8 * s + 6], x[8 * s + 7]);
     return __builtin_bit_cast(bf16x8, p);
 }
+#define ATTN_STEP(KT, BUF, KREG, VREG) \
+            { LAS unsigned char* kb = kbuf + BUF * 9216; LAS unsigned char* vb = vbuf + BUF * 8704; \
+            *(LAS u32x4*)(kb + lr * 144 + lsg * 16) = KREG; \
+            { u32x2 a; a.x = VREG.x; a.y = VREG.y; u32x2 c; c.x = VREG.z; c.y = VREG.w; \
+              *(LAS u32x2*)(vb + lr * 136 + lsg * 16) = a; *(LAS u32x2*)(vb + lr * 136 + lsg * 16 + 8) = c; } \
+            __syncthreads(); \
+            if (KT + 2 <= kthi) { KREG = *(const u32x4*)(kgp + (size_t)(KT + 2) * 64 * 512); VREG = *(const u32x4*)(vgp + (KT + 2) * 64); } \
+            if (KT + 8 >= cc && KT <= cc) { \
+                f32x16 s0, s1; \
+_Pragma("unroll") \
+                for (int i = 0; i < 16; ++i) { s0[i] = 0.f; s1[i] = 0.f; } \
+_Pragma("unroll") \
+                for (int ks = 0; ks < 4; ++ks) { \
+                    const bf16x8 k0 = *(const LAS bf16x8*)(kb + n * 144 + ks * 32 + gq * 16), k1 = *(const LAS bf16x8*)(kb + (32 + n) * 144 + ks * 32 + gq * 16); \
+                    s0 = MFMA32(k0, Qf[ks], s0); s1 = MFMA32(k1, Qf[ks], s1); \
+                } \
+                const int delta = cc - (KT); \
+                if (delta >= 3) { const float cb = bth[256]; \
+_Pragma("unroll") \
+                    for (int i = 0; i < 16; ++i) { s0[i] += cb; s1[i] += cb; } \
+                } else { const int base = 64 * delta + qh * 32 + n + 128; \
+_Pragma("unroll") \
+                    for (int i = 0; i < 16; ++i) { const int key = crow(i, gq); int i0 = base - key, i1 = base - key - 32; \
+                        i0 = i0 > 256 ? 256 : i0; i1 = i1 > 256 ? 256 : i1; i0 = i0 < 0 ? 0 : i0; i1 = i1 < 0 ? 0 : i1; \
+                        s0[i] += bth[i0]; s1[i] += bth[i1]; } \
+                } \
+                float mx = s0[0]; \
+_Pragma("unroll") \
+                for (int i = 1; i < 16; ++i) mx = fmaxf(mx, s0[i]); \
+_Pragma("unroll") \
+                for (int i = 0; i < 16; ++i) mx = fmaxf(mx, s1[i]); \
+                mx = fmaxf(mx, shx(mx, lane, 32)); \
+                const float mnew = fmaxf(mrun, mx), alpha = __expf(mrun - mnew); mrun = mnew; \
+                float ps = 0.f; \
+_Pragma("unroll") \
+                for (int i = 0; i < 16; ++i) { s0[i] = __expf(s0[i] - mnew); s1[i] = __expf(s1[i] - mnew); ps += s0[i] + s1[i]; } \
+                lrun = lrun * alpha + ps; \
+_Pragma("unroll") \
+                for (int i = 0; i < 16; ++i) { O0[i] *= alpha; O1[i] *= alpha; } \
+_Pragma("unroll") \
+                for (int kg = 0; kg < 2; ++kg) \
+_Pragma("unroll") \
+                    for (int s = 0; s < 2; ++s) { \
+                        const bf16x8 Pf = pack_step(kg == 0 ? s0 : s1, s); \
+                        const LAS unsigned char* v0 = vb + n * 136 + 64 * kg + 32 * s + 8 * gq; \
+                        const s16x4 lo0 = *(const LAS s16x4*)(v0), hi0 = *(const LAS s16x4*)(v0 + 16); \
+                        const s16x4 lo1 = *(const LAS s16x4*)(v0 + 32 * 136), hi1 = *(const LAS s16x4*)(v0 + 32 * 136 + 16); \
+                        const bf16x8 V0 = __builtin_shufflevector(lo0, hi0, 0, 1, 2, 3, 4, 5, 6, 7), V1 = __builtin_shufflevector(lo1, hi1, 0, 1, 2, 3, 4, 5, 6, 7); \
+                        O0 = MFMA32(V0, Pf, O0); O1 = MFMA32(V1, Pf, O1); \
+                    } \
+            } }
 DI void attn_phase(const Params& P, int l, LAS unsigned char* lds, int wave_s) {
     const int tid_ = opaque_tid(wave_s), lane = tid_ & 63, wave = __builtin_amdgcn_readfirstlane(tid_ >> 6);
     unsigned char* ws = P.ws;
     const bf16_t* Q = (const bf16_t*)(ws + OFF_Q); const bf16_t* K = (const bf16_t*)(ws + OFF_K); const bf16_t* VT = (const bf16_t*)(ws + OFF_VT);
-    bf16_t* ZA = (bf16_t*)(ws + OFF_XN);
+    bf16_t* ZA = (bf16_t*)P.out;
     LAS float* bt = (LAS float*)lds;
     LAS unsigned char* kbuf = lds + 8448;
     LAS unsigned char* vbuf = kbuf + 2 * 9216;
@@ -642,59 +712,11 @@
         const LAS float* bth = bt + hd * 257;
         const bf16_t* kgp = K + ((size_t)b * SEQ + lr) * 512 + hd * 64 + lsg * 8;
         const bf16_t* vgp = VT + (((size_t)b * 8 + hd) * 64 + lr) * SEQ + lsg * 8;
-        u32x4 kreg = *(const u32x4*)(kgp + (size_t)ktlo * 64 * 512), vreg = *(const u32x4*)(vgp + ktlo * 64);
-        for (int kt = ktlo; kt <= kthi; ++kt) {
-            const int buf = (kt - ktlo) & 1;
-            LAS unsigned char* kb = kbuf + buf * 9216; LAS unsigned char* vb = vbuf + buf * 8704;
-            *(LAS u32x4*)(kb + lr * 144 + lsg * 16) = kreg;
-            { u32x2 a; a.x = vreg.x; a.y = vreg.y; u32x2 c; c.x = vreg.z; c.y = vreg.w;
-              *(LAS u32x2*)(vb + lr * 136 + lsg * 16) = a; *(LAS u32x2*)(vb + lr * 136 + lsg * 16 + 8) = c; }
-            __syncthreads();
-            if (kt < kthi) { kreg = *(const u32x4*)(kgp + (size_t)(kt + 1) * 64 * 512); vreg = *(const u32x4*)(vgp + (kt + 1) * 64); }
-            if (kt + 8 >= cc && kt <= cc) {
-                f32x16 s0, s1;
-#pragma unroll
-                for (int i = 0; i < 16; ++i) { s0[i] = 0.f; s1[i] = 0.f; }
-#pragma unroll
-                for (int ks = 0; ks < 4; ++ks) {
-                    const bf16x8 k0 = *(const LAS bf16x8*)(kb + n * 144 + ks * 32 + gq * 16), k1 = *(const LAS bf16x8*)(kb + (32 + n) * 144 + ks * 32 + gq * 16);
-                    s0 = MFMA32(k0, Qf[ks], s0); s1 = MFMA32(k1, Qf[ks], s1);
-                }
-                const int delta = cc - kt;
-                if (delta >= 3) { const float cb = bth[256];
-#pragma unroll
-                    for (int i = 0; i < 16; ++i) { s0[i] += cb; s1[i] += cb; }
-                } else { const int base = 64 * delta + qh * 32 + n + 128;
-#pragma unroll
-                    for (int i = 0; i < 16; ++i) { const int key = crow(i, gq); int i0 = base - key, i1 = base - key - 32;
-                        i0 = i0 > 256 ? 256 : i0; i1 = i1 > 256 ? 256 : i1; i0 = i0 < 0 ? 0 : i0; i1 = i1 < 0 ? 0 : i1;
-                        s0[i] += bth[i0]; s1[i] += bth[i1]; }
-                }
-                float mx = s0[0];
-#pragma unroll
-                for (int i = 1; i < 16; ++i) mx = fmaxf(mx, s0[i]);
-#pragma unroll
-                for (int i = 0; i < 16; ++i) mx = fmaxf(mx, s1[i]);
-                mx = fmaxf(mx, shx(mx, lane, 32));
-                const float mnew = fmaxf(mrun, mx), alpha = __expf(mrun - mnew); mrun = mnew;
-                float ps = 0.f;
-#pragma unroll
-                for (int i = 0; i < 16; ++i) { s0[i] = __expf(s0[i] - mnew); s1[i] = __expf(s1[i] - mnew); ps += s0[i] + s1[i]; }
-                lrun = lrun * alpha + ps;
-#pragma unroll
-                for (int i = 0; i < 16; ++i) { O0[i] *= alpha; O1[i] *= alpha; }
-#pragma unroll
-                for (int kg = 0; kg < 2; ++kg)
-#pragma unroll
-                    for (int s = 0; s < 2; ++s) {
-                        const bf16x8 Pf = pack_step(kg == 0 ? s0 : s1, s);
-                        const LAS unsigned char* v0 = vb + n * 136 + 64 * kg + 32 * s + 8 * gq;
-                        const s16x4 lo0 = *(const LAS s16x4*)(v0), hi0 = *(const LAS s16x4*)(v0 + 16);
-                        const s16x4 lo1 = *(const LAS s16x4*)(v0 + 32 * 136), hi1 = *(const LAS s16x4*)(v0 + 32 * 136 + 16);
-                        const bf16x8 V0 = __builtin_shufflevector(lo0, hi0, 0, 1, 2, 3, 4, 5, 6, 7), V1 = __builtin_shufflevector(lo1, hi1, 0, 1, 2, 3, 4, 5, 6, 7);
-                        O0 = MFMA32(V0, Pf, O0); O1 = MFMA32(V1, Pf, O1);
-                    }
-            }
+        u32x4 kregA = *(const u32x4*)(kgp + (size_t)ktlo * 64 * 512), vregA = *(const u32x4*)(vgp + ktlo * 64);
+        u32x4 kregB = *(const u32x4*)(kgp + (size_t)(ktlo + 1) * 64 * 512), vregB = *(const u32x4*)(vgp + (ktlo + 1) * 64);
+        for (int kt = ktlo; kt <= kthi; kt += 2) {
+            ATTN_STEP(kt, 0, kregA, vregA)
+            ATTN_STEP(kt + 1, 1, kregB, vregB)
         }
         lrun += shx(lrun, lane, 32);
         const float inv = 1.f / lrun;
@@ -729,24 +751,31 @@
         for (int lg = bx; lg < 128; lg += G) s5_tables(P, lds, lg);
         __syncthreads();
         LAS float* scr = (LAS float*)(lds + wave * 8704);
-        for (int l = 0; l < NL; ++l) {
-            for (int f = 0; f < 2; ++f) {
+        for (int it = gw; it < 4 * 11776; it += NGW) {
+            const int l = it / 11776; int r = it - l * 11776;
+            if (r < 6 * 1408) {
+                const int which = r / 1408, f = which & 1, kind = which >> 1; r -= which * 1408;
                 bf16_t* wgu = (bf16_t*)(ws + OFF_WGU + (size_t)(l * 2 + f) * SZ_WGU);
-                cvt_matrix(P.in[I_WGATE] + (size_t)(l * 2 + f) * 1024 * 2816, 1024, 2816, wgu, 1024, 0, 1, scr, gw, NGW, lane);
-                cvt_matrix(P.in[I_WUP] + (size_t)(l * 2 + f) * 1024 * 2816, 1024, 2816, wgu, 1024, 0, 2, scr, gw, NGW, lane);
-                cvt_matrix(P.in[I_WDOWN] + (size_t)(l * 2 + f) * 2816 * 1024, 2816, 1024, (bf16_t*)(ws + OFF_WD + (size_t)(l * 2 + f) * SZ_WD), 2816, 0, 0, scr, gw, NGW, lane);
-            }
-            cvt_matrix(P.in[I_WIN] + (size_t)l * 1024 * 4096, 1024, 4096, (bf16_t*)(ws + OFF_WIN + (size_t)l * SZ_WIN), 1024, 0, 3, scr, gw, NGW, lane);
-            bf16_t* wgl = (bf16_t*)(ws + OFF_WGL + (size_t)l * SZ_WGL);
-            cvt_matrix(P.in[I_GLUV] + (size_t)l * 512 * 512, 512, 512, wgl, 512, 0, 1, scr, gw, NGW, lane);
-            cvt_matrix(P.in[I_GLUG] + (size_t)l * 512 * 512, 512, 512, wgl, 512, 0, 2, scr, gw, NGW, lane);
-            bf16_t* wout = (bf16_t*)(ws + OFF_WOUT + (size_t)l * SZ_WOUT);
-            cvt_matrix(P.in[I_OSSM] + (size_t)l * 512 * 1024, 512, 1024, wout, 1024, 0, 0, scr, gw, NGW, lane);
-            cvt_matrix(P.in[I_OATT] + (size_t)l * 512 * 1024, 512, 1024, wout, 1024, 512, 0, scr, gw, NGW, lane);
-            cvt_matrix(P.in[I_WO] + (size_t)l * 1024 * 1024, 1024, 1024, (bf16_t*)(ws + OFF_WO + (size_t)l * SZ_WO), 1024, 0, 0, scr, gw, NGW, lane);
-        }
-        }
-        ew_phase(P, P.in[I_X], false, 0.f, nullptr, P.in[I_GAINS], wave);
+                const float* gk = P.in[I_GAINS] + (size_t)(l * 6 + 4 * f) * 1024;
+                if (kind == 0) cvt_item(P.in[I_WGATE] + (size_t)(l * 2 + f) * 1024 * 2816, 1024, 2816, wgu, 1024, 0, 1, scr, r, lane, gk);
+                else if (kind == 1) cvt_item(P.in[I_WUP] + (size_t)(l * 2 + f) * 1024 * 2816, 1024, 2816, wgu, 1024, 0, 2, scr, r, lane, gk);
+                else cvt_item(P.in[I_WDOWN] + (size_t)(l * 2 + f) * 2816 * 1024, 2816, 1024, (bf16_t*)(ws + OFF_WD + (size_t)(l * 2 + f) * SZ_WD), 2816, 0, 0, scr, r, lane);
+                continue;
+            }
+            r -= 6 * 1408;
+            if (r < 2048) { cvt_item(P.in[I_WIN] + (size_t)l * 1024 * 4096, 1024, 4096, (bf16_t*)(ws + OFF_WIN + (size_t)l * SZ_WIN), 1024, 0, 3, scr, r, lane, P.in[I_GAINS] + (size_t)(l * 6 + 2) * 1024); continue; }
+            r -= 2048;
+            if (r < 256) { const int gsel = r >> 7; r &= 127;
+                cvt_item(P.in[gsel ? I_GLUG : I_GLUV] + (size_t)l * 512 * 512, 512, 512, (bf16_t*)(ws + OFF_WGL + (size_t)l * SZ_WGL), 512, 0, 1 + gsel, scr, r, lane); continue; }
+            r -= 256;
+            if (r < 512) { const int osel = r >> 8; r &= 255;
+                cvt_item(P.in[osel ? I_OATT : I_OSSM] + (size_t)l * 512 * 1024, 512, 1024, (bf16_t*)(ws + OFF_WOUT + (size_t)l * SZ_WOUT), 1024, osel * 512, 0, scr, r, lane); continue; }
+            r -= 512;
+            cvt_item(P.in[I_WO] + (size_t)l * 1024 * 1024, 1024, 1024, (bf16_t*)(ws + OFF_WO + (size_t)l * SZ_WO), 1024, 0, 0, scr, r, lane);
+        }
+        __syncthreads();
+        }
+        ew_phase(P, true, false, 0.f, nullptr, wave);
         __syncthreads();
     }
     grid.sync();
@@ -759,7 +788,7 @@
             const int f = s >> 1;
             pg8::Gemm g{(const char*)(ws + OFF_XN), (const char*)(ws + OFF_WGU + (size_t)(l * 2 + f) * SZ_WGU), 1024, 1024, (size_t)256 * 1024 * 2, 0, (size_t)256 * 1024 * 2, 0, 16, 0};
             pg8::Order S; S.init(256, 22, 1, 0, G, bx);
-            EpiGated<0> E{(bf16_t*)(ws + OFF_H), 2816};
+            EpiGated<0> E{(bf16_t*)(ws + OFF_H), 2816, (const float*)(ws + OFF_RS)};
             _Pragma("unroll 1") for (int rep_ = 0; rep_ < REP_GEMM; ++rep_) pg8::gemm_phase(lds, g, S, E, wave);
             GSYNC();
             gfin = pg8::Gemm{(const char*)(ws + OFF_H), (const char*)(ws + OFF_WD + (size_t)(l * 2 + f) * SZ_WD), 2816, 2816, (size_t)256 * 2816 * 2, 0, (size_t)256 * 2816 * 2, 0, 44, 0};
@@ -767,7 +796,7 @@
             {
                 pg8::Gemm g{(const char*)(ws + OFF_XN), (const char*)(ws + OFF_WIN + (size_t)l * SZ_WIN), 1024, 1024, (size_t)256 * 1024 * 2, 0, (size_t)256 * 1024 * 2, 0, 16, 0};
                 pg8::Order S; S.init(256, 16, 1, 0, G, bx);
-                EpiWin E{(bf16_t*)(ws + OFF_U), (bf16_t*)(ws + OFF_Q), (bf16_t*)(ws + OFF_K), (bf16_t*)(ws + OFF_VT), (bf16_t*)(ws + OFF_M1), (bf16_t*)(ws + OFF_SB)};
+                EpiWin E{(bf16_t*)(ws + OFF_U), (bf16_t*)(ws + OFF_Q), (bf16_t*)(ws + OFF_K), (bf16_t*)(ws + OFF_VT), (bf16_t*)(ws + OFF_M1), (bf16_t*)(ws + OFF_SB), (const float*)(ws + OFF_RS)};
                 _Pragma("unroll 1") for (int rep_ = 0; rep_ < REP_GEMM; ++rep_) pg8::gemm_phase(lds, g, S, E, wave);
             }
             GSYNC();
@@ -792,12 +821,12 @@
             {
                 pg8::Gemm g{(const char*)(ws + OFF_Q), (const char*)(ws + OFF_WGL + (size_t)l * SZ_WGL), 512, 512, (size_t)256 * 512 * 2, 0, (size_t)256 * 512 * 2, 0, 8, 0};
                 pg8::Order S; S.init(256, 4, 1, 0, G, bx);
-                EpiGated<1> E{(bf16_t*)(ws + OFF_XN), 1024};
+                EpiGated<1> E{(bf16_t*)P.out, 1024, nullptr};
                 _Pragma("unroll 1") for (int rep_ = 0; rep_ < REP_GEMM; ++rep_) pg8::gemm_phase(lds, g, S, E, wave);
             }
             GSYNC();
             {
-                pg8::Gemm g{(const char*)(ws + OFF_XN), (const char*)(ws + OFF_WOUT + (size_t)l * SZ_WOUT), 1024, 1024, (size_t)256 * 1024 * 2, 0, (size_t)256 * 1024 * 2, 0, 16, 0};
+                pg8::Gemm g{(const char*)P.out, (const char*)(ws + OFF_WOUT + (size_t)l * SZ_WOUT), 1024, 1024, (size_t)256 * 1024 * 2, 0, (size_t)256 * 1024 * 2, 0, 16, 0};
                 pg8::Order S; S.init(256, 4, 1, 0, G, bx);
                 EpiMerge E{(const bf16_t*)(ws + OFF_M1), (const bf16_t*)(ws + OFF_SB), (bf16_t*)(ws + OFF_K), wave};
                 _Pragma("unroll 1") for (int rep_ = 0; rep_ < REP_GEMM; ++rep_) pg8::gemm_phase(lds, g, S, E, wave);
@@ -813,8 +842,7 @@
         GSYNC();
         {
             const float* gains = P.in[I_GAINS];
-            ew_phase(P, P.out, true, s == 1 ? 1.f : 0.5f, gains + (size_t)(2 * step + 1) * 1024, step == 11 ? nullptr : gains + (size_t)(2 * step + 2) * 1024, wave);
-            _Pragma("unroll 1") for (int re_ = 0; re_ < REP_EW; ++re_) ew_phase(P, P.out, false, 0.f, nullptr, step == 11 ? nullptr : gains + (size_t)(2 * step + 2) * 1024, wave);
+            ew_phase(P, false, step == 11, s == 1 ? 1.f : 0.5f, gains + (size_t)(2 * step + 1) * 1024, wave);
             if (s == 0) { _Pragma("unroll 1") for (int rb_ = 0; rb_ < REP_BUILD; ++rb_) build_w12(P, l, wave); }
         }
         if (step != 11) GSYNC();
```

Result: faster. 14.62 ms (-3.7%).
